# Kernel optimization log

Measured on AMD Instinct MI355X. Metric: run time of the kernel, lower is better.

Reference implementation:

```python
"""Hybrid bidirectional encoder trunk (DEPTH layers) applied to two request batches with shared weights.

Each layer (macaron + Griffin-style gated parallel mixers):
  h = x + 1/2 * SwiGLU_1(RMSNorm(x))
  u = RMSNorm(h);  [qA,kA,vA | qB,kB,vB | qC,kC,vC] = u @ w_in   (one combined projection)
  A: windowed GQA (+-128 tokens) with per-head sink logit, rotary, banded 128-blocks
  B: dilated sliding-window attention, head groups (128,1),(512,4),(2048,16), keys gathered by stride,
     group outputs weighted by their softmax denominators, rotary
  C: dense bidirectional GQA with per-head RMS-normalised q/k and 2-D axial rotary (row = t//GRID_W,
     col = t%GRID_W), swept in 128-query blocks
  branch_i = y_i @ w_branch[rows_i]  (each to D_MODEL);  g = sigmoid(u @ w_gate + b_gate) (3 per-channel gates)
  h = h + (sum_i g_i * branch_i) @ w_o
  x = h + 1/2 * SwiGLU_2(RMSNorm(h))
final RMSNorm.
Inputs: x_prompt (BATCH, SEQ, D_MODEL), x_sample (DEC_BATCH, DEC_SEQ, D_MODEL), per-layer weights stacked on axis 0.
Outputs: (y_prompt (BATCH, SEQ, D_MODEL), y_sample (DEC_BATCH, DEC_SEQ, D_MODEL)).
"""
import jax, jax.numpy as jnp
from jax import lax

D_MODEL = 2048
BATCH = 1
SEQ = 16384
DEPTH = 4
DEC_BATCH = 4
DEC_SEQ = 8192

HEAD_DIM = 128
A_Q_HEADS = 4
A_KV_HEADS = 2
A_HALF_WINDOW = 128
B_GROUPS = ((128, 1), (512, 4), (2048, 16))
B_HEADS_PER_GROUP = 2
B_HEADS = B_HEADS_PER_GROUP * len(B_GROUPS)
C_Q_HEADS = 6
C_KV_HEADS = 2
C_BLOCK = 128
GRID_W = 64
ROPE_THETA = 10000.0
D_FF = 5632
N_BRANCH = 3
NORM_EPS = 1e-6
MASK_VALUE = -1e30

A_Q = A_Q_HEADS * HEAD_DIM
A_KV = A_KV_HEADS * HEAD_DIM
B_W = B_HEADS * HEAD_DIM
C_Q = C_Q_HEADS * HEAD_DIM
C_KV = C_KV_HEADS * HEAD_DIM
A_WIDTH = A_Q + 2 * A_KV
B_WIDTH = 3 * B_W
C_WIDTH = C_Q + 2 * C_KV
IN_WIDTH = A_WIDTH + B_WIDTH + C_WIDTH


def rms_norm(x, g):
    xf = x.astype(jnp.float32)
    y = xf * lax.rsqrt(jnp.mean(xf * xf, axis=-1, keepdims=True) + NORM_EPS)
    return (y * g.astype(jnp.float32)).astype(x.dtype)


def rope_angles(pos, dim):
    inv = ROPE_THETA ** (-jnp.arange(0, dim, 2, dtype=jnp.float32) / dim)
    return pos.astype(jnp.float32)[:, None] * inv[None, :]


def apply_rope(x, ang):
    cos = jnp.cos(ang)[None, :, None, :]
    sin = jnp.sin(ang)[None, :, None, :]
    xf = x.astype(jnp.float32)
    x1, x2 = jnp.split(xf, 2, axis=-1)
    out = jnp.concatenate([x1 * cos - x2 * sin, x2 * cos + x1 * sin], axis=-1)
    return out.astype(x.dtype)


def apply_axial_rope(x, ang_row, ang_col):
    half = HEAD_DIM // 2
    return jnp.concatenate([apply_rope(x[..., :half], ang_row), apply_rope(x[..., half:], ang_col)], axis=-1)


def swiglu(x, w_in, w_out):
    gate, up = jnp.split(x @ w_in, 2, axis=-1)
    return (jax.nn.silu(gate) * up) @ w_out


def banded_attention(q, k, v, half_window, sink=None):
    """Bidirectional sliding-window attention, |i - j| <= half_window, in banded blocks.
    q (N, L, Hkv, G, Dh); k, v (N, L, Hkv, Dh); sink optional (Hkv, G) logits.
    Returns out (N, L, Hkv, G, Dh) and lse (N, L, Hkv, G) float32 (log softmax denominator)."""
    n, L, hkv, g, dh = q.shape
    blk = half_window
    nb = -(-L // blk)
    lp = nb * blk
    padq = lp - L
    qp = jnp.pad(q, ((0, 0), (0, padq), (0, 0), (0, 0), (0, 0)))
    kp = jnp.pad(k, ((0, 0), (blk, padq + blk), (0, 0), (0, 0)))
    vp = jnp.pad(v, ((0, 0), (blk, padq + blk), (0, 0), (0, 0)))
    qb = qp.reshape(n, nb, blk, hkv, g, dh)
    kb = kp.reshape(n, nb + 2, blk, hkv, dh)
    vb = vp.reshape(n, nb + 2, blk, hkv, dh)
    kw = jnp.concatenate([kb[:, :-2], kb[:, 1:-1], kb[:, 2:]], axis=2)
    vw = jnp.concatenate([vb[:, :-2], vb[:, 1:-1], vb[:, 2:]], axis=2)
    s = jnp.einsum('nbqhgd,nbkhd->nbhgqk', qb, kw, preferred_element_type=jnp.float32) * (dh ** -0.5)
    qpos = jnp.arange(nb)[:, None, None] * blk + jnp.arange(blk)[None, :, None]
    kpos = jnp.arange(nb)[:, None, None] * blk - blk + jnp.arange(3 * blk)[None, None, :]
    valid = (jnp.abs(qpos - kpos) <= half_window) & (kpos >= 0) & (kpos < L)
    s = jnp.where(valid[None, :, None, None], s, MASK_VALUE)
    lse = jax.nn.logsumexp(s, axis=-1)
    if sink is not None:
        lse = jnp.logaddexp(lse, sink.astype(jnp.float32)[None, None, :, :, None])
    p = jnp.exp(s - lse[..., None])
    out = jnp.einsum('nbhgqk,nbkhd->nbqhgd', p.astype(v.dtype), vw)
    out = out.reshape(n, lp, hkv, g, dh)[:, :L]
    lse = lse.transpose(0, 1, 4, 2, 3).reshape(n, lp, hkv, g)[:, :L]
    return out, lse


def mixer_a(q, k, v, sink, ang):
    b, s = q.shape[:2]
    q = apply_rope(q, ang)
    k = apply_rope(k, ang)
    q5 = q.reshape(b, s, A_KV_HEADS, A_Q_HEADS // A_KV_HEADS, HEAD_DIM)
    out, _ = banded_attention(q5, k, v, A_HALF_WINDOW, sink)
    return out.reshape(b, s, A_Q)


def mixer_b(q, k, v, ang):
    b, s = q.shape[:2]
    q = apply_rope(q, ang)
    k = apply_rope(k, ang)
    hpg = B_HEADS_PER_GROUP
    outs, lses = [], []
    for gi, (window, dil) in enumerate(B_GROUPS):
        sl = slice(gi * hpg, (gi + 1) * hpg)

        def to_residue(t):
            t = t[:, :, sl].reshape(b, s // dil, dil, hpg, HEAD_DIM).transpose(0, 2, 1, 3, 4)
            return t.reshape(b * dil, s // dil, hpg, HEAD_DIM)

        o, l = banded_attention(to_residue(q)[:, :, :, None], to_residue(k), to_residue(v), window // (2 * dil))
        o = o.reshape(b, dil, s // dil, hpg, HEAD_DIM).transpose(0, 2, 1, 3, 4).reshape(b, s, hpg, HEAD_DIM)
        l = l.reshape(b, dil, s // dil, hpg).transpose(0, 2, 1, 3).reshape(b, s, hpg)
        outs.append(o)
        lses.append(l)
    lse = jnp.stack(lses, axis=2)
    wts = jax.nn.softmax(lse, axis=2)
    o = jnp.stack(outs, axis=2) * wts[..., None].astype(q.dtype)
    return o.reshape(b, s, B_W)


def mixer_c(q, k, v, gq, gk, ang_row, ang_col):
    b, s = q.shape[:2]
    q = apply_axial_rope(rms_norm(q, gq), ang_row, ang_col)
    k = apply_axial_rope(rms_norm(k, gk), ang_row, ang_col)
    nb = s // C_BLOCK
    grp = C_Q_HEADS // C_KV_HEADS
    qblocks = q.reshape(b, nb, C_BLOCK, C_KV_HEADS, grp, HEAD_DIM).transpose(1, 0, 2, 3, 4, 5)
    scale = HEAD_DIM ** -0.5

    def attend(qblk):
        sc = jnp.einsum('bqhgd,bkhd->bhgqk', qblk, k, preferred_element_type=jnp.float32) * scale
        p = jax.nn.softmax(sc, axis=-1)
        return jnp.einsum('bhgqk,bkhd->bqhgd', p.astype(v.dtype), v)

    out = lax.map(attend, qblocks)
    return out.transpose(1, 0, 2, 3, 4, 5).reshape(b, s, C_Q)


def encoder_layer(x, g_ffn1, w_ffn1_in, w_ffn1_out, g_mix, w_in, a_sink, c_q_norm, c_k_norm,
                  w_branch, w_gate, b_gate, w_o, g_ffn2, w_ffn2_in, w_ffn2_out, ang, ang_row, ang_col):
    b, s, _ = x.shape
    h = x + 0.5 * swiglu(rms_norm(x, g_ffn1), w_ffn1_in, w_ffn1_out)
    u = rms_norm(h, g_mix)
    proj = u @ w_in
    o = 0
    def take(width, heads):
        return proj[..., o:o + width].reshape(b, s, heads, HEAD_DIM)
    qa = take(A_Q, A_Q_HEADS); o += A_Q
    ka = take(A_KV, A_KV_HEADS); o += A_KV
    va = take(A_KV, A_KV_HEADS); o += A_KV
    qb = take(B_W, B_HEADS); o += B_W
    kb = take(B_W, B_HEADS); o += B_W
    vb = take(B_W, B_HEADS); o += B_W
    qc = take(C_Q, C_Q_HEADS); o += C_Q
    kc = take(C_KV, C_KV_HEADS); o += C_KV
    vc = take(C_KV, C_KV_HEADS)
    ya = mixer_a(qa, ka, va, a_sink, ang)
    yb = mixer_b(qb, kb, vb, ang)
    yc = mixer_c(qc, kc, vc, c_q_norm, c_k_norm, ang_row, ang_col)
    br_a = ya @ w_branch[:A_Q]
    br_b = yb @ w_branch[A_Q:A_Q + B_W]
    br_c = yc @ w_branch[A_Q + B_W:]
    gates = jax.nn.sigmoid(u @ w_gate + b_gate).reshape(b, s, N_BRANCH, D_MODEL)
    merged = gates[:, :, 0] * br_a + gates[:, :, 1] * br_b + gates[:, :, 2] * br_c
    h = h + merged @ w_o
    return h + 0.5 * swiglu(rms_norm(h, g_ffn2), w_ffn2_in, w_ffn2_out)


def run_trunk(x, g_ffn1, w_ffn1_in, w_ffn1_out, g_mix, w_in, a_sink, c_q_norm, c_k_norm,
              w_branch, w_gate, b_gate, w_o, g_ffn2, w_ffn2_in, w_ffn2_out, g_final):
    s = x.shape[1]
    pos = jnp.arange(s)
    ang = rope_angles(pos, HEAD_DIM)
    rows = s // GRID_W
    row_id = jnp.repeat(jnp.arange(rows), GRID_W)
    col_id = jnp.tile(jnp.arange(GRID_W), rows)
    ang_row = rope_angles(row_id, HEAD_DIM // 2)
    ang_col = rope_angles(col_id, HEAD_DIM // 2)
    for l in range(DEPTH):
        x = encoder_layer(x, g_ffn1[l], w_ffn1_in[l], w_ffn1_out[l], g_mix[l], w_in[l], a_sink[l],
                          c_q_norm[l], c_k_norm[l], w_branch[l], w_gate[l], b_gate[l], w_o[l],
                          g_ffn2[l], w_ffn2_in[l], w_ffn2_out[l], ang, ang_row, ang_col)
    return rms_norm(x, g_final)


def setup_inputs(seed: int = 0) -> dict:
    key = jax.random.key(seed)
    ks = jax.random.split(key, 24)
    f32 = jnp.float32

    def nrm(k, shape, fan):
        return jax.random.normal(k, shape, f32) * (fan ** -0.5)

    def gain(k, shape):
        return 1.0 + 0.02 * jax.random.normal(k, shape, f32)

    w_branch = jnp.concatenate([
        nrm(ks[10], (DEPTH, A_Q, D_MODEL), A_Q),
        nrm(ks[11], (DEPTH, B_W, D_MODEL), B_W),
        nrm(ks[12], (DEPTH, C_Q, D_MODEL), C_Q)], axis=1)
    return {
        "x_prompt": jax.random.normal(ks[0], (BATCH, SEQ, D_MODEL), f32),
        "x_sample": jax.random.normal(ks[1], (DEC_BATCH, DEC_SEQ, D_MODEL), f32),
        "g_ffn1": gain(ks[2], (DEPTH, D_MODEL)),
        "w_ffn1_in": nrm(ks[3], (DEPTH, D_MODEL, 2 * D_FF), D_MODEL),
        "w_ffn1_out": nrm(ks[4], (DEPTH, D_FF, D_MODEL), D_FF),
        "g_mix": gain(ks[5], (DEPTH, D_MODEL)),
        "w_in": nrm(ks[6], (DEPTH, D_MODEL, IN_WIDTH), D_MODEL),
        "a_sink": 0.1 * jax.random.normal(ks[7], (DEPTH, A_KV_HEADS, A_Q_HEADS // A_KV_HEADS), f32),
        "c_q_norm": gain(ks[8], (DEPTH, HEAD_DIM)),
        "c_k_norm": gain(ks[9], (DEPTH, HEAD_DIM)),
        "w_branch": w_branch,
        "w_gate": nrm(ks[13], (DEPTH, D_MODEL, N_BRANCH * D_MODEL), D_MODEL),
        "b_gate": 0.1 * jax.random.normal(ks[14], (DEPTH, N_BRANCH * D_MODEL), f32),
        "w_o": nrm(ks[15], (DEPTH, D_MODEL, D_MODEL), D_MODEL),
        "g_ffn2": gain(ks[16], (DEPTH, D_MODEL)),
        "w_ffn2_in": nrm(ks[17], (DEPTH, D_MODEL, 2 * D_FF), D_MODEL),
        "w_ffn2_out": nrm(ks[18], (DEPTH, D_FF, D_MODEL), D_FF),
        "g_final": gain(ks[19], (D_MODEL,)),
    }


def reference(x_prompt, x_sample, g_ffn1, w_ffn1_in, w_ffn1_out, g_mix, w_in, a_sink, c_q_norm, c_k_norm,
              w_branch, w_gate, b_gate, w_o, g_ffn2, w_ffn2_in, w_ffn2_out, g_final):
    y_prompt = run_trunk(x_prompt, g_ffn1, w_ffn1_in, w_ffn1_out, g_mix, w_in, a_sink, c_q_norm, c_k_norm,
                         w_branch, w_gate, b_gate, w_o, g_ffn2, w_ffn2_in, w_ffn2_out, g_final)
    y_sample = run_trunk(x_sample, g_ffn1, w_ffn1_in, w_ffn1_out, g_mix, w_in, a_sink, c_q_norm, c_k_norm,
                         w_branch, w_gate, b_gate, w_o, g_ffn2, w_ffn2_in, w_ffn2_out, g_final)
    return (y_prompt, y_sample)
```

## Files before the change

### kernel.hip

```cpp
#include <hip/hip_runtime.h>
#include <cstdio>
#include <cstdint>
#define PROBE_MODE 3
#ifndef REP_MASK
#define REP_MASK 0
#endif

#define LAS __attribute__((address_space(3)))
#define GAS __attribute__((address_space(1)))
typedef unsigned short bf16_t;
typedef short bf16x8 __attribute__((ext_vector_type(8)));
typedef short s16x4 __attribute__((ext_vector_type(4)));
typedef float f32x2 __attribute__((ext_vector_type(2)));
typedef float f32x4 __attribute__((ext_vector_type(4)));
typedef float f32x16 __attribute__((ext_vector_type(16)));
typedef unsigned u32x2 __attribute__((ext_vector_type(2)));
typedef unsigned u32x4 __attribute__((ext_vector_type(4)));

constexpr int DM = 2048, DFF = 5632, DEPTH = 4, NSTEP = 2 * DEPTH;
constexpr int S_P = 16384, S_S = 8192;
constexpr int M = 49152;
constexpr int INW = 4608, GATEW = 6144, PGW = INW + GATEW, NFF2 = 2 * DFF;
constexpr int COL_QA = 0, COL_KA = 512, COL_VA = 768, COL_QB = 1024, COL_KB = 1792, COL_VB = 2560, COL_QC = 3328, COL_KC = 4096, COL_VC = 4352;
constexpr int YCOL_A = 0, YCOL_B = 512, YCOL_C = 1280;
constexpr float NORM_EPS = 1e-6f;

__device__ __forceinline__ unsigned cvt_pk_bf16(float lo, float hi) { unsigned r; asm volatile("v_cvt_pk_bf16_f32 %0, %1, %2" : "=v"(r) : "v"(lo), "v"(hi)); return r; }
__device__ __forceinline__ float bf_lo(unsigned w) { return __uint_as_float(w << 16); }
__device__ __forceinline__ float bf_hi(unsigned w) { return __uint_as_float(w & 0xffff0000u); }
__device__ __forceinline__ unsigned f2bf(float f) { unsigned u = __float_as_uint(f); return (u + 0x7fffu + ((u >> 16) & 1u)) >> 16; }
__device__ __forceinline__ unsigned pk2(float lo, float hi) { return f2bf(lo) | (f2bf(hi) << 16); }

namespace pg8 {
constexpr int BM = 256, BK = 64, HALF = 128, HTB = HALF * BK * 2, STAGE_BYTES = 8 * HTB, NXCD = 8;
__host__ __device__ __forceinline__ int lds_byte(int r, int c) { const int st = (r >> 4) * 2 + (c >> 5), rr = r & 15, cc = c & 31, ob = rr * 64 + cc * 2; return st * 1024 + (ob ^ (((ob >> 9) & 1) << 5)); }
__host__ __device__ __forceinline__ void stage_rc(int b, int& R, int& C) { const int st = b / 1024, sb = b % 1024, swz = sb ^ (((sb >> 9) & 1) << 5); R = (st >> 1) * 16 + swz / 64; C = (st & 1) * 32 + (swz % 64) / 2; }
__host__ __device__ __forceinline__ int perm32(int rho) { const int n = rho >> 4, i = rho & 15; return 8 * (i >> 2) + 4 * n + (i & 3); }

struct Unit { int pm, pn, k0, nt, seg; };
struct StaticOrder {
    int nM, nN, nwg, G, c, WGM;
    __device__ void init(int M_, int N_, int G_, int c_, int wgm) { nM = M_ / BM; nN = N_ / BM; nwg = nM * nN; G = G_; c = c_; WGM = wgm; }
    __device__ bool next(int i, int& pm, int& pn) const {
        const long L = (long)i * G + c; if (L >= nwg) return false;
        int wgid = (int)L; { const int q = nwg / NXCD, r = nwg % NXCD, xcd = wgid % NXCD, off = wgid / NXCD; wgid = (xcd < r ? xcd * (q + 1) : r * (q + 1) + (xcd - r) * q) + off; }
        const int nig = WGM * nN, gid = wgid / nig, fm = gid * WGM, gsz = (nM - fm) < WGM ? (nM - fm) : WGM;
        pm = fm + ((wgid % nig) % gsz); pn = (wgid % nig) / gsz; return true;
    }
};
struct PlainSched { StaticOrder so; int nt;
    __device__ __forceinline__ bool next(int i, Unit& u) const { u.k0 = 0; u.nt = nt; u.seg = 0; return so.next(i, u.pm, u.pn); } };
struct ChainSched { StaticOrder so;
    __device__ __forceinline__ bool next(int i, Unit& u) const { const int t = i / 3, sg = i - 3 * t; u.seg = sg; u.k0 = sg == 0 ? 0 : (sg == 1 ? 512 : 1280); u.nt = sg == 0 ? 8 : 12; return so.next(t, u.pm, u.pn); } };

typedef f32x4 Acc[2][2][4][2];

struct EpiSwiglu { static constexpr bool PERM = true, CHAIN = false; bf16_t* O;
    __device__ __forceinline__ void operator()(Acc& acc, const Unit& u, int wr, int wc, int fr, int fq) const {
        const int row0 = u.pm * BM + wr * 64 + fr, col0 = u.pn * HALF + wc * 32 + 8 * fq;
#pragma unroll
        for (int ai = 0; ai < 2; ++ai)
#pragma unroll
            for (int m = 0; m < 4; ++m) { bf16_t* rowp = O + (size_t)(row0 + ai * HALF + m * 16) * DFF + col0; float v[8];
#pragma unroll
                for (int n = 0; n < 2; ++n)
#pragma unroll
                    for (int j = 0; j < 4; ++j) { const float g = acc[ai][0][m][n][j], up = acc[ai][1][m][n][j];
                        const float e = __builtin_amdgcn_exp2f(g * -1.4426950408889634f); v[4 * n + j] = g * up * __builtin_amdgcn_rcpf(1.0f + e); }
                u32x4 w; w.x = cvt_pk_bf16(v[0], v[1]); w.y = cvt_pk_bf16(v[2], v[3]); w.z = cvt_pk_bf16(v[4], v[5]); w.w = cvt_pk_bf16(v[6], v[7]);
                *(u32x4*)rowp = w; }
    }
};
__device__ __forceinline__ f32x4 dpp_xor1(f32x4 v) { f32x4 r;
#pragma unroll
    for (int j = 0; j < 4; ++j) r[j] = __int_as_float(__builtin_amdgcn_mov_dpp(__float_as_int(v[j]), 0xB1, 0xF, 0xF, true));
    return r; }
struct EpiResid { static constexpr bool PERM = false, CHAIN = false; const float* r0; const float* r1; int split; float* out; float alpha; int mode; float* scratch;
    __device__ __forceinline__ void operator()(Acc& acc, const Unit& u, int wr, int wc, int fr, int fq) const {
        if (REP_MASK && mode == 1) return;
        const int rowt = u.pm * BM; const float* rb = rowt < split ? r0 + (size_t)rowt * DM : r1 + (size_t)(rowt - split) * DM;
        const int odd = fr & 1;
        const int rloc = wr * 64 + (fr & ~1), col0 = u.pn * BM + wc * 32 + 4 * fq + 16 * odd; float* ob = out + (size_t)rowt * DM;
#pragma unroll
        for (int ai = 0; ai < 2; ++ai) {
            f32x4 r[4][2][2];
#pragma unroll
            for (int m = 0; m < 4; ++m) { const size_t off = (size_t)(rloc + ai * HALF + m * 16) * DM + col0;
#pragma unroll
                for (int bj = 0; bj < 2; ++bj)
#pragma unroll
                    for (int x = 0; x < 2; ++x) r[m][bj][x] = *(const f32x4*)(rb + off + bj * HALF + (size_t)x * DM); }
#pragma unroll
            for (int m = 0; m < 4; ++m) { const size_t off = (size_t)(rloc + ai * HALF + m * 16) * DM + col0;
#pragma unroll
                for (int bj = 0; bj < 2; ++bj) { const f32x4 a0 = acc[ai][bj][m][0], a1 = acc[ai][bj][m][1];
                    const f32x4 rcv = dpp_xor1(odd ? a0 : a1);
                    const f32x4 vx = odd ? rcv : a0, vy = odd ? a1 : rcv;
                    *(f32x4*)(ob + off + bj * HALF) = r[m][bj][0] + vx * alpha; *(f32x4*)(ob + off + bj * HALF + DM) = r[m][bj][1] + vy * alpha; } }
            asm volatile("" ::: "memory"); }
    }
};
struct EpiProjGate { static constexpr bool PERM = true, CHAIN = false; bf16_t* proj; bf16_t* gates; const float* bias;
    __device__ __forceinline__ void operator()(Acc& acc, const Unit& u, int wr, int wc, int fr, int fq) const {
        const int row0 = u.pm * BM + wr * 64 + fr; const bool isg = u.pn >= INW / BM;
        const int col0 = (isg ? (u.pn - INW / BM) * BM : u.pn * BM) + wc * 32 + 8 * fq;
        bf16_t* base = isg ? gates : proj; const int ldc = isg ? GATEW : INW;
        f32x4 bv[2][2];
#pragma unroll
        for (int bj = 0; bj < 2; ++bj)
#pragma unroll
            for (int n = 0; n < 2; ++n) bv[bj][n] = isg ? *(const f32x4*)(bias + col0 + bj * HALF + 4 * n) : (f32x4){0.f, 0.f, 0.f, 0.f};
#pragma unroll
        for (int ai = 0; ai < 2; ++ai)
#pragma unroll
            for (int m = 0; m < 4; ++m) { bf16_t* rowp = base + (size_t)(row0 + ai * HALF + m * 16) * ldc + col0;
#pragma unroll
                for (int bj = 0; bj < 2; ++bj) { f32x4 v0 = acc[ai][bj][m][0] + bv[bj][0], v1 = acc[ai][bj][m][1] + bv[bj][1];
                    if (isg) {
#pragma unroll
                        for (int j = 0; j < 4; ++j) { v0[j] = __builtin_amdgcn_rcpf(1.0f + __builtin_amdgcn_exp2f(v0[j] * -1.4426950408889634f)); v1[j] = __builtin_amdgcn_rcpf(1.0f + __builtin_amdgcn_exp2f(v1[j] * -1.4426950408889634f)); } }
                    u32x4 w; w.x = cvt_pk_bf16(v0[0], v0[1]); w.y = cvt_pk_bf16(v0[2], v0[3]); w.z = cvt_pk_bf16(v1[0], v1[1]); w.w = cvt_pk_bf16(v1[2], v1[3]);
                    *(u32x4*)(rowp + bj * HALF) = w; } }
    }
};
struct EpiBranch { static constexpr bool PERM = true, CHAIN = true; const bf16_t* gates; bf16_t* O;
    __device__ __forceinline__ void operator()(Acc& acc, const Unit& u, int wr, int wc, int fr, int fq) const {
        const int row0 = u.pm * BM + wr * 64 + fr, col0 = u.pn * BM + wc * 32 + 8 * fq; const int seg = u.seg;
        const int no = seg == 0 ? 0 : (seg == 1 ? DM : 2 * DM), dofs = seg == 2 ? 2 * DM : no + DM;
#pragma unroll
        for (int ai = 0; ai < 2; ++ai) {
            u32x4 gn[4][2], gd[4][2];
#pragma unroll
            for (int m = 0; m < 4; ++m)
#pragma unroll
                for (int bj = 0; bj < 2; ++bj) { const bf16_t* gp = gates + (size_t)(row0 + ai * HALF + m * 16) * GATEW + col0 + bj * HALF;
                    gn[m][bj] = *(const u32x4*)(gp + no); if (seg != 2) gd[m][bj] = *(const u32x4*)(gp + dofs); else gd[m][bj] = (u32x4){0u, 0u, 0u, 0u}; }
#pragma unroll
            for (int m = 0; m < 4; ++m) { const size_t row = (size_t)(row0 + ai * HALF + m * 16);
#pragma unroll
                for (int bj = 0; bj < 2; ++bj) { const u32x4 a = gn[m][bj]; float s[8];
                    s[0] = bf_lo(a.x); s[1] = bf_hi(a.x); s[2] = bf_lo(a.y); s[3] = bf_hi(a.y); s[4] = bf_lo(a.z); s[5] = bf_hi(a.z); s[6] = bf_lo(a.w); s[7] = bf_hi(a.w);
                    if (seg != 2) { const u32x4 b = gd[m][bj]; float d[8];
                        d[0] = bf_lo(b.x); d[1] = bf_hi(b.x); d[2] = bf_lo(b.y); d[3] = bf_hi(b.y); d[4] = bf_lo(b.z); d[5] = bf_hi(b.z); d[6] = bf_lo(b.w); d[7] = bf_hi(b.w);
#pragma unroll
                        for (int j = 0; j < 8; ++j) s[j] = s[j] * __builtin_amdgcn_rcpf(fmaxf(d[j], 1e-30f));
                    }
#pragma unroll
                    for (int j = 0; j < 4; ++j) { acc[ai][bj][m][0][j] *= s[j]; acc[ai][bj][m][1][j] *= s[4 + j]; }
                    if (seg == 2) { const f32x4 v0 = acc[ai][bj][m][0], v1 = acc[ai][bj][m][1];
                        u32x4 w; w.x = cvt_pk_bf16(v0[0], v0[1]); w.y = cvt_pk_bf16(v0[2], v0[3]); w.z = cvt_pk_bf16(v1[0], v1[1]); w.w = cvt_pk_bf16(v1[2], v1[3]);
                        *(u32x4*)(O + row * DM + col0 + bj * HALF) = w; } } }
            asm volatile("" ::: "memory"); }
    }
};

template <class Epi, class Sched>
__device__ __forceinline__ void gemm_phase(LAS unsigned char* lds, const bf16_t* Ag, const bf16_t* Btg, const int Kp, const Sched& S, const Epi& E) {
    int tid = threadIdx.x; asm volatile("" : "+v"(tid));
    const int wid = __builtin_amdgcn_readfirstlane(tid >> 6), lane = tid & 63, wr = wid >> 2, wc = wid & 3, fr = lane & 15, fq = lane >> 4;
    unsigned voffA[2], voffB[2];
#pragma unroll
    for (int i = 0; i < 2; ++i) { int R, C; stage_rc(tid * 16 + i * 8192, R, C); const int Rb = Epi::PERM ? ((R & ~31) + perm32(R & 31)) : R;
        voffA[i] = (unsigned)(R * Kp + C) * 2u; voffB[i] = (unsigned)(Rb * Kp + C) * 2u; }
    const size_t kstep = (size_t)(BK * 2);
    const size_t hstep = (size_t)HALF * Kp * 2;
    const size_t tstep = 2 * hstep;
    const unsigned ldsw = (unsigned)wid * 1024u;
    const int aoff = lds_byte(wr * 64 + fr, fq * 8), boff = lds_byte(wc * 32 + fr, fq * 8);
#define PG8_SA(b, h) (((b) * 2 + (h)) * HTB)
#define PG8_SB(b, h) ((4 + (b) * 2 + (h)) * HTB)
#define PG8_STAGE(bufoff, gbase, voff) do { _Pragma("unroll") for (int _i = 0; _i < 2; ++_i) \
        __builtin_amdgcn_global_load_lds((const unsigned*)((const char*)(gbase) + (voff)[_i]), (LAS unsigned*)(lds + (bufoff) + ldsw + _i * 8192), 16, 0, 0); } while (0)
#define PG8_LDA(dst, b, h) do { _Pragma("unroll") for (int m = 0; m < 4; ++m) _Pragma("unroll") for (int k = 0; k < 2; ++k) dst[m][k] = *(const LAS bf16x8*)(lds + PG8_SA(b, h) + aoff + m * 2048 + k * 1024); } while (0)
#define PG8_LDB(dst, b, h) do { _Pragma("unroll") for (int n = 0; n < 2; ++n) _Pragma("unroll") for (int k = 0; k < 2; ++k) dst[n][k] = *(const LAS bf16x8*)(lds + PG8_SB(b, h) + boff + n * 2048 + k * 1024); } while (0)
#define PG8_MMA(ai, bj, At, Bt) do { __builtin_amdgcn_s_setprio(1); _Pragma("unroll") for (int m = 0; m < 4; ++m) _Pragma("unroll") for (int n = 0; n < 2; ++n) _Pragma("unroll") for (int k = 0; k < 2; ++k) \
        acc[ai][bj][m][n] = __builtin_amdgcn_mfma_f32_16x16x32_bf16(Bt[n][k], At[m][k], acc[ai][bj][m][n], 0, 0, 0); __builtin_amdgcn_s_setprio(0); } while (0)
#define PG8_WAIT_V(n) asm volatile("s_waitcnt vmcnt(" #n ")" ::: "memory")
#define PG8_WAIT_L(n) asm volatile("s_waitcnt lgkmcnt(" #n ")" ::: "memory")
#define PG8_BAR __builtin_amdgcn_s_barrier()
#define PG8_SCHED __builtin_amdgcn_sched_barrier(0)
    Unit cur, nxt; int ui = 0;
    if (!S.next(0, cur)) return;
    Acc acc;
#pragma unroll
    for (int a = 0; a < 2; ++a)
#pragma unroll
        for (int b = 0; b < 2; ++b)
#pragma unroll
            for (int m = 0; m < 4; ++m)
#pragma unroll
                for (int n = 0; n < 2; ++n) acc[a][b][m][n] = (f32x4){0.f, 0.f, 0.f, 0.f};
    bf16x8 At[4][2], B0[2][2], B1[2][2];
    const char* cA = (const char*)Ag + (size_t)cur.pm * tstep + (size_t)cur.k0 * 2; const char* cB = (const char*)Btg + (size_t)cur.pn * tstep + (size_t)cur.k0 * 2;
    PG8_STAGE(PG8_SB(0, 0), cB, voffB); PG8_STAGE(PG8_SB(0, 1), cB + hstep, voffB); PG8_STAGE(PG8_SA(0, 0), cA, voffA); PG8_STAGE(PG8_SA(0, 1), cA + hstep, voffA);
    if (wr == 1) PG8_BAR;
    PG8_WAIT_V(2); PG8_BAR;
    PG8_STAGE(PG8_SB(1, 0), cB + kstep, voffB); PG8_STAGE(PG8_SA(1, 0), cA + kstep, voffA); PG8_STAGE(PG8_SB(1, 1), cB + hstep + kstep, voffB);
    PG8_WAIT_V(6); PG8_BAR;
    for (;;) {
        const bool has_next = S.next(ui + 1, nxt);
        const char* nA = has_next ? (const char*)Ag + (size_t)nxt.pm * tstep + (size_t)nxt.k0 * 2 : cA; const char* nB = has_next ? (const char*)Btg + (size_t)nxt.pn * tstep + (size_t)nxt.k0 * 2 : cB;
        const int nt = cur.nt;
        for (int t = 0; t < nt; t += 2) {
            const bool last = (t == nt - 2);
            const char* a1 = cA + (size_t)(t + 1) * kstep;
            const char* a2 = last ? nA : cA + (size_t)(t + 2) * kstep; const char* b2 = last ? nB : cB + (size_t)(t + 2) * kstep;
            const char* a3 = a2 + kstep; const char* b3 = b2 + kstep;
            PG8_LDB(B0, 0, 0); PG8_LDB(B1, 0, 1); PG8_SCHED; PG8_LDA(At, 0, 0); PG8_STAGE(PG8_SA(1, 1), a1 + hstep, voffA);
            PG8_WAIT_V(8); PG8_WAIT_L(0); PG8_BAR; PG8_MMA(0, 0, At, B0); PG8_MMA(0, 1, At, B1); PG8_BAR; PG8_SCHED;
            PG8_LDA(At, 0, 1); PG8_STAGE(PG8_SB(0, 0), b2, voffB); PG8_STAGE(PG8_SB(0, 1), b2 + hstep, voffB); PG8_STAGE(PG8_SA(0, 0), a2, voffA);
            PG8_WAIT_V(8); PG8_WAIT_L(0); PG8_BAR; PG8_MMA(1, 0, At, B0); PG8_MMA(1, 1, At, B1); PG8_BAR; PG8_SCHED;
            PG8_LDB(B0, 1, 0); PG8_LDB(B1, 1, 1); PG8_SCHED; PG8_LDA(At, 1, 0); PG8_STAGE(PG8_SA(0, 1), a2 + hstep, voffA);
            PG8_WAIT_V(8); PG8_WAIT_L(0); PG8_BAR; PG8_MMA(0, 0, At, B0); PG8_MMA(0, 1, At, B1); PG8_BAR; PG8_SCHED;
            PG8_LDA(At, 1, 1); PG8_STAGE(PG8_SB(1, 0), b3, voffB); PG8_STAGE(PG8_SB(1, 1), b3 + hstep, voffB); PG8_STAGE(PG8_SA(1, 0), a3, voffA);
            PG8_WAIT_V(8); PG8_WAIT_L(0); PG8_BAR; PG8_MMA(1, 0, At, B0); PG8_MMA(1, 1, At, B1); PG8_BAR; PG8_SCHED;
        }
        if (wr == 0) PG8_BAR;
        E(acc, cur, wr, wc, fr, fq);
        if (!has_next) break;
        if (!Epi::CHAIN || cur.seg == 2) {
#pragma unroll
            for (int a = 0; a < 2; ++a)
#pragma unroll
                for (int b = 0; b < 2; ++b)
#pragma unroll
                    for (int m = 0; m < 4; ++m)
#pragma unroll
                        for (int n = 0; n < 2; ++n) acc[a][b][m][n] = (f32x4){0.f, 0.f, 0.f, 0.f};
        }
        cur = nxt; cA = nA; cB = nB; ++ui;
        if (wr == 1) PG8_BAR;
    }
    PG8_WAIT_V(0);
    PG8_BAR;
#undef PG8_SA
#undef PG8_SB
#undef PG8_STAGE
#undef PG8_LDA
#undef PG8_LDB
#undef PG8_MMA
#undef PG8_WAIT_V
#undef PG8_WAIT_L
#undef PG8_BAR
#undef PG8_SCHED
}
}

namespace att {
constexpr int D = 128, NW = 8, QBLK = 32, KVBLK = 64;
constexpr float SCALE = 0.088388347648318440f;
constexpr float THR = 8.f;
constexpr size_t SHM_V = KVBLK * D * 2, SHM_K = KVBLK * D * 2, SHM_ATTN = 2 * SHM_V + 2 * SHM_K + NW * 64 * 4;
#define KSWZ(row, colB) ((row) * 256 + ((colB) ^ (((row) & 7) << 4)))
#define SBAR() __builtin_amdgcn_sched_barrier(0)
__device__ __forceinline__ int crow(int r, int hi) { return (r & 3) + 8 * (r >> 2) + 4 * hi; }
__device__ __forceinline__ unsigned cvtpk(float lo, float hi) { unsigned r; asm volatile("v_cvt_pk_bf16_f32 %0, %1, %2" : "=v"(r) : "v"(lo), "v"(hi)); return r; }

__device__ __forceinline__ void partialSM(f32x16& p0, f32x16& p1, float& m_reg, float& mn, float& alpha) {
  constexpr float C = SCALE * 1.4426950408889634f;
  float pmax = p0[0];
#pragma unroll
  for (int r = 1; r < 16; ++r) pmax = fmaxf(pmax, p0[r]);
#pragma unroll
  for (int r = 0; r < 16; ++r) pmax = fmaxf(pmax, p1[r]);
  { auto rr = __builtin_amdgcn_permlane32_swap(__float_as_uint(pmax), __float_as_uint(pmax), false, false);
    pmax = fmaxf(__uint_as_float(rr[0]), __uint_as_float(rr[1])); }
  if (__builtin_expect(__all(pmax - m_reg <= THR / SCALE), 1)) { mn = m_reg; alpha = 1.f; }
  else { mn = fmaxf(m_reg, pmax); alpha = __builtin_amdgcn_exp2f((m_reg - mn) * C); m_reg = mn; }
  float mnC = -mn * C;
#pragma unroll
  for (int r = 0; r < 16; ++r) p0[r] = fmaf(p0[r], C, mnC);
#pragma unroll
  for (int r = 0; r < 16; ++r) p1[r] = fmaf(p1[r], C, mnC);
#pragma unroll
  for (int r = 0; r < 16; ++r) p0[r] = __builtin_amdgcn_exp2f(p0[r]);
}
__device__ __forceinline__ void finishSM(f32x16& p0, f32x16& p1, float alpha, float& l_reg, bf16x8& pa0, bf16x8& pa1, bf16x8& pa2, bf16x8& pa3) {
#pragma unroll
  for (int r = 0; r < 16; ++r) p1[r] = __builtin_amdgcn_exp2f(p1[r]);
  float ps = 0;
#pragma unroll
  for (int r = 0; r < 16; ++r) ps += p0[r];
#pragma unroll
  for (int r = 0; r < 16; ++r) ps += p1[r];
  { auto rr = __builtin_amdgcn_permlane32_swap(__float_as_uint(ps), __float_as_uint(ps), false, false);
    ps = __uint_as_float(rr[0]) + __uint_as_float(rr[1]); }
  l_reg = l_reg * alpha + ps;
#define PK4(P, BASE, OUT) do { unsigned a0 = cvtpk(P[BASE + 0], P[BASE + 1]), a1 = cvtpk(P[BASE + 2], P[BASE + 3]);   \
    unsigned b0 = cvtpk(P[BASE + 4], P[BASE + 5]), b1 = cvtpk(P[BASE + 6], P[BASE + 7]);                              \
    auto r0 = __builtin_amdgcn_permlane32_swap(a0, b0, false, false); auto r1 = __builtin_amdgcn_permlane32_swap(a1, b1, false, false); \
    u32x4 w = {r0[0], r1[0], r0[1], r1[1]}; OUT = *reinterpret_cast<bf16x8*>(&w); } while (0)
  PK4(p0, 0, pa0); PK4(p0, 8, pa1); PK4(p1, 0, pa2); PK4(p1, 8, pa3);
#undef PK4
}
__device__ __forceinline__ void qkt(f32x16& p0, f32x16& p1, const char* Ks, const bf16x8* qr, int r32, int hi) {
  p0 = f32x16{}; p1 = f32x16{};
#pragma unroll
  for (int d0 = 0; d0 < 8; ++d0) { int cb = (d0 * 16 + hi * 8) * 2;
    bf16x8 b0 = *reinterpret_cast<const bf16x8*>(Ks + KSWZ(r32, cb));
    bf16x8 b1 = *reinterpret_cast<const bf16x8*>(Ks + KSWZ(32 + r32, cb));
    p0 = __builtin_amdgcn_mfma_f32_32x32x16_bf16(b0, qr[d0], p0, 0, 0, 0);
    p1 = __builtin_amdgcn_mfma_f32_32x32x16_bf16(b1, qr[d0], p1, 0, 0, 0); }
}
__device__ __forceinline__ int v_st(int k, int c) { const int kk = (k & ~0xC) | ((k & 4) << 1) | ((k & 8) >> 1); return ((kk >> 3) * 4 + (c >> 5)) * 512 + ((kk & 7) * 32 + (c & 31)) * 2; }
__device__ __forceinline__ int v_rd_base(int lane) { return ((lane & 3) << 3) | (((lane >> 2) & 3) << 6) | (((lane >> 4) & 1) << 5) | (((lane >> 5) & 1) << 8); }
constexpr int v_rd_off(int d0, int ks, int half) { return d0 * 512 + ks * 4096 + half * 2048; }
template <int OFF> __device__ __forceinline__ s16x4 tr_read(int vb) {
  s16x4 r; asm volatile("ds_read_b64_tr_b16 %0, %1 offset:%2" : "=&v"(r) : "v"(vb), "i"(OFF) : "memory"); return r;
}
template <int D0> __device__ __forceinline__ void pv_one(f32x16& od, int vb, bf16x8 pa0, bf16x8 pa1, bf16x8 pa2, bf16x8 pa3) {
  const s16x4 l0 = tr_read<v_rd_off(D0, 0, 0)>(vb), h0 = tr_read<v_rd_off(D0, 0, 1)>(vb), l1 = tr_read<v_rd_off(D0, 1, 0)>(vb), h1 = tr_read<v_rd_off(D0, 1, 1)>(vb);
  const s16x4 l2 = tr_read<v_rd_off(D0, 2, 0)>(vb), h2 = tr_read<v_rd_off(D0, 2, 1)>(vb), l3 = tr_read<v_rd_off(D0, 3, 0)>(vb), h3 = tr_read<v_rd_off(D0, 3, 1)>(vb);
  asm volatile("s_waitcnt lgkmcnt(0)" ::: "memory"); SBAR();
#define PK(L, H) (bf16x8){L[0], L[1], L[2], L[3], H[0], H[1], H[2], H[3]}
  od = __builtin_amdgcn_mfma_f32_32x32x16_bf16(pa0, PK(l0, h0), od, 0, 0, 0);
  od = __builtin_amdgcn_mfma_f32_32x32x16_bf16(pa1, PK(l1, h1), od, 0, 0, 0);
  od = __builtin_amdgcn_mfma_f32_32x32x16_bf16(pa2, PK(l2, h2), od, 0, 0, 0);
  od = __builtin_amdgcn_mfma_f32_32x32x16_bf16(pa3, PK(l3, h3), od, 0, 0, 0);
#undef PK
}
__device__ __forceinline__ void pv_d0(f32x16* o, int vb, bf16x8 pa0, bf16x8 pa1, bf16x8 pa2, bf16x8 pa3) {
  pv_one<0>(o[0], vb, pa0, pa1, pa2, pa3); pv_one<1>(o[1], vb, pa0, pa1, pa2, pa3); pv_one<2>(o[2], vb, pa0, pa1, pa2, pa3); pv_one<3>(o[3], vb, pa0, pa1, pa2, pa3);
}
__device__ __forceinline__ void bmask(f32x16& p0, f32x16& p1, int dq0, int kj0, int hw, int L) {
  const float ninf = -__builtin_inff();
#pragma unroll
  for (int r = 0; r < 16; ++r) { const int c = (r & 3) + 8 * (r >> 2);
    const bool ok0 = ((unsigned)(dq0 + c + hw) <= (unsigned)(2 * hw)) && ((unsigned)(kj0 + c) < (unsigned)L);
    const bool ok1 = ((unsigned)(dq0 + c + 32 + hw) <= (unsigned)(2 * hw)) && ((unsigned)(kj0 + c + 32) < (unsigned)L);
    p0[r] = ok0 ? p0[r] : ninf; p1[r] = ok1 ? p1[r] : ninf; }
}
struct Band { int i0, L, hw, tlo; float m0, l0; float* lse; long lse_ld; };

template <bool BAND>
__device__ __forceinline__ void attn_body(const bf16_t* __restrict__ Qb, const bf16_t* __restrict__ Kh, const bf16_t* __restrict__ Vh, bf16_t* __restrict__ Ob,
                                          const long ldq, const long ldk, const long ldo, const int NT, const Band bd, char* lds) {
  int tid = threadIdx.x; asm volatile("" : "+v"(tid));
  const int wid = tid >> 6, lane = tid & 63, r32 = lane & 31, hi = lane >> 5;
  char* V_lds = lds; char* K_lds = lds + 2 * SHM_V;
  float* ws = (float*)(lds + 2 * SHM_V + 2 * SHM_K) + wid * 64; float* li_l = ws; float* al_l = ws + 32;
  float m_reg = BAND ? bd.m0 : -1e30f, l_reg = BAND ? bd.l0 : 0.f; f32x16 o[4] = {}; bf16x8 qr[8];
  const bf16_t* Qw = Qb + (long)(wid * QBLK + r32) * ldq + hi * 8;
#pragma unroll
  for (int d0 = 0; d0 < 8; ++d0) qr[d0] = *reinterpret_cast<const bf16x8*>(Qw + d0 * 16);
  const int sr = tid >> 4, sc = (tid & 15) * 8, vst0 = v_st(sr, sc), vst1 = v_st(32 + sr, sc);
  const int vb0 = (int)(uintptr_t)V_lds + v_rd_base(lane);
  const int qi = BAND ? bd.i0 + wid * QBLK + r32 : 0;
  struct { bf16x8 vs0, vs1, ks0, ks1; } sr_[2];
#define KROW(k) (BAND ? (long)min(max((k), 0), bd.L - 1) : (long)(k))
#define SLOAD(i, jt) do { const int k0_ = (BAND ? bd.tlo + (jt) : (jt)) * KVBLK; const long ra_ = KROW(k0_ + sr) * ldk + sc, rb_ = KROW(k0_ + 32 + sr) * ldk + sc; \
    sr_[i].vs0 = *reinterpret_cast<const bf16x8*>(Vh + ra_); sr_[i].vs1 = *reinterpret_cast<const bf16x8*>(Vh + rb_); \
    sr_[i].ks0 = *reinterpret_cast<const bf16x8*>(Kh + ra_); sr_[i].ks1 = *reinterpret_cast<const bf16x8*>(Kh + rb_); } while (0)
#define SWRITE(b, i) do { *(bf16x8*)(V_lds + (b) * SHM_V + vst0) = sr_[i].vs0;          \
    *(bf16x8*)(V_lds + (b) * SHM_V + vst1) = sr_[i].vs1; int kc = sc * 2;               \
    *(bf16x8*)(K_lds + (b) * SHM_K + KSWZ(sr, kc)) = sr_[i].ks0;                       \
    *(bf16x8*)(K_lds + (b) * SHM_K + KSWZ(32 + sr, kc)) = sr_[i].ks1; } while (0)
#define SWAIT() asm volatile("s_waitcnt vmcnt(4)" ::: "memory")
#define RESC(a) do { if (__any((a) < 1.f)) { if (hi == 0) al_l[r32] = (a); asm volatile("s_waitcnt lgkmcnt(0)" ::: "memory"); \
    _Pragma("unroll") for (int d = 0; d < 4; ++d) _Pragma("unroll") for (int r = 0; r < 16; ++r) o[d][r] *= al_l[crow(r, hi)]; } } while (0)
#define BMASK(P0, P1, jt) do { if (BAND) { const int kt_ = (bd.tlo + (jt)) * KVBLK + 4 * hi; bmask(P0, P1, kt_ - qi, kt_, bd.hw, bd.L); } } while (0)
  f32x16 pA0, pA1, pB0, pB1; float mnA, mnB, alA, alB; bf16x8 pa0, pa1, pa2, pa3;
  constexpr int SE = 0, SO = 1;
  SLOAD(SE, 0); asm volatile("s_waitcnt vmcnt(0)" ::: "memory"); SWRITE(0, SE); __syncthreads();
  qkt(pA0, pA1, K_lds, qr, r32, hi); BMASK(pA0, pA1, 0); partialSM(pA0, pA1, m_reg, mnA, alA);
  SLOAD(SO, 1); if (2 < NT) SLOAD(SE, 2);
  SWAIT(); SWRITE(1, SO); __syncthreads();
  for (int j = 1; j + 1 < NT; j += 2) {
    SBAR(); qkt(pB0, pB1, K_lds + SHM_K, qr, r32, hi);
    finishSM(pA0, pA1, alA, l_reg, pa0, pa1, pa2, pa3); SBAR();
    SLOAD(SO, j + 2); SBAR();
    pv_d0(o, vb0, pa0, pa1, pa2, pa3); BMASK(pB0, pB1, j); partialSM(pB0, pB1, m_reg, mnB, alB);
    __syncthreads(); SWAIT(); SWRITE(0, SE);
    RESC(alB); __syncthreads();
    SBAR(); qkt(pA0, pA1, K_lds, qr, r32, hi);
    finishSM(pB0, pB1, alB, l_reg, pa0, pa1, pa2, pa3); SBAR();
    if (j + 3 < NT) SLOAD(SE, j + 3); SBAR();
    pv_d0(o, vb0 + (int)SHM_V, pa0, pa1, pa2, pa3); BMASK(pA0, pA1, j + 1); partialSM(pA0, pA1, m_reg, mnA, alA);
    __syncthreads(); SWAIT(); SWRITE(1, SO);
    RESC(alA); __syncthreads();
  }
  SBAR(); qkt(pB0, pB1, K_lds + SHM_K, qr, r32, hi);
  finishSM(pA0, pA1, alA, l_reg, pa0, pa1, pa2, pa3); SBAR();
  pv_d0(o, vb0, pa0, pa1, pa2, pa3); BMASK(pB0, pB1, NT - 1); partialSM(pB0, pB1, m_reg, mnB, alB);
  __syncthreads(); RESC(alB);
  finishSM(pB0, pB1, alB, l_reg, pa0, pa1, pa2, pa3); SBAR();
  pv_d0(o, vb0 + (int)SHM_V, pa0, pa1, pa2, pa3);
  if (hi == 0) li_l[r32] = l_reg; asm volatile("s_waitcnt lgkmcnt(0)" ::: "memory");
  float rli[16];
#pragma unroll
  for (int r = 0; r < 16; ++r) rli[r] = __builtin_amdgcn_rcpf(li_l[crow(r, hi)]);
  bf16_t* Ow = Ob + (long)(wid * QBLK) * ldo;
  const int odd = lane & 1;
#pragma unroll
  for (int r = 0; r < 16; r += 2) { const long orow = crow(r, hi) + odd;
#pragma unroll
    for (int d0 = 0; d0 < 4; ++d0) { const float a = o[d0][r] * rli[r], b = o[d0][r + 1] * rli[r + 1];
      const float snd = odd ? a : b;
      const float rcv = __int_as_float(__builtin_amdgcn_mov_dpp(__float_as_int(snd), 0xB1, 0xF, 0xF, true));
      const unsigned pk = odd ? cvtpk(rcv, b) : cvtpk(a, rcv);
      *(unsigned*)(Ow + orow * ldo + d0 * 32 + (r32 & ~1)) = pk; } }
  if (BAND) { if (bd.lse != nullptr && hi == 0) bd.lse[(long)(wid * QBLK + r32) * bd.lse_ld] = m_reg * SCALE + __logf(l_reg); }
  __syncthreads();
#undef KROW
#undef SLOAD
#undef SWRITE
#undef SWAIT
#undef RESC
#undef BMASK
}
}

constexpr size_t MiB = 1u << 20;
constexpr size_t WS_CTL = 0, CTL_ZERO_BYTES = 1 * MiB;
constexpr size_t WS_ROPE = 1 * MiB;
constexpr size_t WS_ROPEX = 9 * MiB;
constexpr size_t WS_LSE = 10 * MiB;
constexpr size_t WS_W = 12 * MiB;
constexpr size_t WO_F1IN = 0, WO_F1OUT = WO_F1IN + (size_t)NFF2 * DM * 2, WO_PG = WO_F1OUT + (size_t)DM * DFF * 2, WO_BR = WO_PG + (size_t)PGW * DM * 2,
                 WO_WO = WO_BR + (size_t)DM * DM * 2, WO_F2IN = WO_WO + (size_t)DM * DM * 2, WO_F2OUT = WO_F2IN + (size_t)NFF2 * DM * 2, W_BYTES = WO_F2OUT + (size_t)DM * DFF * 2;
constexpr size_t WS_U = WS_W + ((W_BYTES + MiB - 1) / MiB) * MiB;
constexpr size_t WS_Y = WS_U + (size_t)M * DM * 2;
constexpr size_t WS_BIG = WS_Y + (size_t)M * DM * 2;
constexpr size_t WS_PROJ = WS_BIG, WS_GATES = WS_BIG + (size_t)M * INW * 2;
constexpr size_t WS_END = WS_GATES + (size_t)M * GATEW * 2;
static_assert((size_t)M * DFF * 2 <= WS_END - WS_BIG, "act fits the overlay");
constexpr int CW_BAR = 4096;

constexpr int RING_OFF = 0, RING_BYTES = 131072;
constexpr int LDSCTL_OFF = RING_BYTES, MISC_OFF = LDSCTL_OFF + 320;
constexpr int LDS_BYTES = 147456;
constexpr int NWAVES = 8;

typedef GAS unsigned gu32;
#define RLX_AGENT __ATOMIC_RELAXED, __HIP_MEMORY_SCOPE_AGENT
#define LDS_WAIT() asm volatile("s_waitcnt lgkmcnt(0)" ::: "memory")

#define XB_TMO      128
#define XB_XCNT(j)  (256  + 64 * (j))
#define XB_XSUB(j)  (1280 + 64 * (j))
#define XB_XGEN(j)  (2304 + 64 * (j))
#define XB_TOP      3328
#define XB_TOPGEN   3392
#define XCD_BAR_WORDS 3456
#define XB_SPIN_CAP (1u << 22)
__device__ __forceinline__ unsigned xb_ld(unsigned* p)              { return __hip_atomic_load(p, __ATOMIC_RELAXED, __HIP_MEMORY_SCOPE_AGENT); }
__device__ __forceinline__ unsigned xb_add(unsigned* p, unsigned v) { return __hip_atomic_fetch_add(p, v, __ATOMIC_RELAXED, __HIP_MEMORY_SCOPE_AGENT); }
__device__ __forceinline__ unsigned xb_xcc_id() { return (unsigned)__builtin_amdgcn_s_getreg((3 << 11) | 20) & 0xFu; }
#define XB_SPIN(cond, bar) do { unsigned _sp = 0; while (cond) { __builtin_amdgcn_s_sleep(1); \
    if ((++_sp & 255u) == 0u) { if (xb_ld(&(bar)[XB_TMO])) break; if (_sp > XB_SPIN_CAP) { atomicAdd(&(bar)[XB_TMO], 1u); break; } } } } while (0)
struct XcdBarrier { unsigned* bar; unsigned x; volatile LAS unsigned* st; };
__device__ __forceinline__ XcdBarrier xcd_barrier_post(unsigned* bar, volatile LAS unsigned* st) {
    XcdBarrier b; b.bar = bar; b.x = xb_xcc_id(); b.st = st;
    if (threadIdx.x == 0) (void)xb_add(&bar[XB_XCNT(b.x)], 1u);
    return b;
}
__device__ __forceinline__ void xcd_barrier_complete(unsigned* bar, unsigned x, unsigned& nloc, unsigned& nx) {
    const unsigned G = gridDim.x * gridDim.y * gridDim.z;
    unsigned sum, cnt, mine, sp = 0u;
    for (;;) {
        sum = 0u; cnt = 0u; mine = 0u;
#pragma unroll
        for (unsigned j = 0; j < 16; ++j) { const unsigned c = xb_ld(&bar[XB_XCNT(j)]); sum += c; cnt += (c > 0u) ? 1u : 0u; mine = (j == x) ? c : mine; }
        if (sum == G) break;
        __builtin_amdgcn_s_sleep(1);
        if ((++sp & 255u) == 0u) { if (xb_ld(&bar[XB_TMO])) break; if (sp > XB_SPIN_CAP) { atomicAdd(&bar[XB_TMO], 1u); break; } }
    }
    nloc = mine > 0u ? mine : 1u; nx = cnt > 0u ? cnt : 1u;
}
__device__ __forceinline__ void xcd_barrier(const XcdBarrier& b) {
    asm volatile("s_waitcnt vmcnt(0)" ::: "memory");
    __syncthreads();
    if (threadIdx.x == 0) {
        unsigned* bar = b.bar;
        __builtin_amdgcn_s_waitcnt(0);
        unsigned nloc = b.st[0], nx = b.st[1];
        if (nloc == 0u) { xcd_barrier_complete(bar, b.x, nloc, nx); b.st[0] = nloc; b.st[1] = nx; }
        const unsigned old = xb_add(&bar[XB_XSUB(b.x)], 1u);
        const unsigned gen = old / nloc;
        if (old + 1u == (gen + 1u) * nloc) {
            __builtin_amdgcn_fence(__ATOMIC_RELEASE, "agent");
            asm volatile("s_waitcnt vmcnt(0)" ::: "memory");
            const unsigned og = xb_add(&bar[XB_TOP], 1u);
            const unsigned tg = og / nx;
            if (og + 1u == (tg + 1u) * nx) xb_add(&bar[XB_TOPGEN], 1u);
            else XB_SPIN(xb_ld(&bar[XB_TOPGEN]) == tg, bar);
            __builtin_amdgcn_fence(__ATOMIC_ACQUIRE, "agent");
            xb_add(&bar[XB_XGEN(b.x)], 1u);
            asm volatile("s_waitcnt vmcnt(0)" ::: "memory");
        } else {
            XB_SPIN(xb_ld(&bar[XB_XGEN(b.x)]) == gen, bar);
            __builtin_amdgcn_fence(__ATOMIC_ACQUIRE, "agent");
            asm volatile("s_waitcnt vmcnt(0)" ::: "memory");
        }
    }
    __syncthreads();
}

__device__ __forceinline__ float wave_sum(float v) {
#pragma unroll
    for (int o = 1; o < 64; o <<= 1) v += __shfl_xor(v, o);
    return v;
}
__device__ __forceinline__ void transpose_item(const float* W, int K, int N, bf16_t* WT, int k0, int n0, int drow, LAS float* scr, int lane) {
#pragma unroll 8
    for (int i = 0; i < 32; ++i) { const int kk = 2 * i + (lane >> 5); scr[kk * 33 + (lane & 31)] = W[(size_t)(k0 + kk) * N + n0 + (lane & 31)]; }
    LDS_WAIT(); asm volatile("" ::: "memory");
    const int c = lane & 7;
#pragma unroll
    for (int j = 0; j < 4; ++j) { const int n = (lane >> 3) + 8 * j; const LAS float* s = scr + (8 * c) * 33 + n;
        u32x4 o; o.x = pk2(s[0 * 33], s[1 * 33]); o.y = pk2(s[2 * 33], s[3 * 33]); o.z = pk2(s[4 * 33], s[5 * 33]); o.w = pk2(s[6 * 33], s[7 * 33]);
        *(GAS u32x4*)(WT + (size_t)(drow + n) * K + k0 + 8 * c) = o; }
    LDS_WAIT(); asm volatile("" ::: "memory");
}
__device__ __forceinline__ void sincos_d(double a, float& s, float& c) {
    const double q = rint(a * 0.63661977236758134308);
    double y = fma(-q, 1.5707963267948966192, a); y = fma(-q, 6.123233995736766e-17, y);
    const double y2 = y * y;
    double sp = 1.0 / 6227020800.0; sp = fma(sp, y2, -1.0 / 39916800.0); sp = fma(sp, y2, 1.0 / 362880.0); sp = fma(sp, y2, -1.0 / 5040.0); sp = fma(sp, y2, 1.0 / 120.0); sp = fma(sp, y2, -1.0 / 6.0); sp = fma(sp, y2, 1.0);
    const double sy = y * sp;
    double cp = -1.0 / 87178291200.0; cp = fma(cp, y2, 1.0 / 479001600.0); cp = fma(cp, y2, -1.0 / 3628800.0); cp = fma(cp, y2, 1.0 / 40320.0); cp = fma(cp, y2, -1.0 / 720.0); cp = fma(cp, y2, 1.0 / 24.0); cp = fma(cp, y2, -0.5); cp = fma(cp, y2, 1.0);
    const int k = (int)q & 3;
    const double ss = (k & 1) ? cp : sy, cc = (k & 1) ? sy : cp;
    s = (float)((k & 2) ? -ss : ss); c = (float)(((k + 1) & 2) ? -cc : cc);
}

struct Args { const float* in[18]; float* out; unsigned char* ws; int ph_lo, ph_hi; };
constexpr int PH_PER_STEP = 10, PH_FINAL = NSTEP * PH_PER_STEP, PH_END = PH_FINAL + 1;

__global__ void __launch_bounds__(NWAVES * 64, 2) fwd_kernel(Args args) {
    extern __shared__ __attribute__((aligned(16))) unsigned char lds[];
    LAS unsigned char* ldsl = (LAS unsigned char*)lds;
    volatile LAS unsigned* MISC = (volatile LAS unsigned*)(ldsl + MISC_OFF);
    const int G = gridDim.x; const int bx = blockIdx.x;
    const int vcu = (G % 8 == 0) ? (bx % 8) * (G / 8) + bx / 8 : bx;
    unsigned char* ws = args.ws;
    gu32* ctl = (gu32*)(ws + WS_CTL);
    for (int u = threadIdx.x; u < (LDS_BYTES - LDSCTL_OFF) / 4; u += NWAVES * 64) ((LAS unsigned*)(ldsl + LDSCTL_OFF))[u] = 0u;
    __syncthreads();
    const int lo = args.ph_lo, hi = args.ph_hi;
    const bool one_launch = (hi - lo) > 1;
    XcdBarrier bar; bar.bar = (unsigned*)(ctl + CW_BAR); bar.x = 0; bar.st = nullptr;
    if (one_launch) bar = xcd_barrier_post((unsigned*)(ctl + CW_BAR), MISC + 8);
    bool first = true;
#ifndef PH_MASK
#define PH_MASK 0xFFFF
#endif
#define PHASE_BEGIN(p) if (((PH_MASK >> ((p) == PH_FINAL ? 10 : (p) % PH_PER_STEP)) & 1) && lo <= (p) && (p) < hi) { if (!first) xcd_barrier(bar); first = false; \
    for (int rep_ = 0; rep_ <= ((REP_MASK >> ((p) == PH_FINAL ? 10 : (p) % PH_PER_STEP)) & 1); ++rep_) {
#define PHASE_END } }

    const float* xp = args.in[0]; const float* xs = args.in[1];
    float* out = args.out;
    f32x2* rope = (f32x2*)(ws + WS_ROPE); f32x2* ropex = (f32x2*)(ws + WS_ROPEX);
    float* lseb = (float*)(ws + WS_LSE);
    bf16_t* U = (bf16_t*)(ws + WS_U); bf16_t* Y = (bf16_t*)(ws + WS_Y);
    bf16_t* ACT = (bf16_t*)(ws + WS_BIG); bf16_t* PROJ = (bf16_t*)(ws + WS_PROJ); bf16_t* GATES = (bf16_t*)(ws + WS_GATES);
    bf16_t* Wb = (bf16_t*)(ws + WS_W);
    const int NGW = G * NWAVES;
#define LOCAL_IDS int tid = threadIdx.x; asm volatile("" : "+v"(tid)); const int lane = tid & 63, wave = __builtin_amdgcn_readfirstlane(tid >> 6), gw = vcu * NWAVES + wave; (void)lane; (void)gw;

    if (lo == 0) {
        int tid = threadIdx.x; asm volatile("" : "+v"(tid));
        const int gt = vcu * NWAVES * 64 + tid, NGT = G * NWAVES * 64;
        for (int e = gt; e < S_P * 64 + 256 * 32; e += NGT) {
            const bool ax = e >= S_P * 64; const int ee = ax ? e - S_P * 64 : e; const int pos = ax ? ee >> 5 : ee >> 6, i = ax ? ee & 31 : ee & 63;
            const double base = ax ? 0.7498942093324559 : 0.8659643233600653; double inv = 1.0; double bp = base; int ii = i;
            for (int b = 0; b < 6; ++b) { if (ii & 1) inv *= bp; bp *= bp; ii >>= 1; }
            float sn, cs; sincos_d((double)pos * inv, sn, cs);
            (ax ? ropex : rope)[ee] = (f32x2){cs, sn};
        }
    }
    for (int s = 0; s < NSTEP; ++s) {
        const int l = s >> 1, which = s & 1, pb = s * PH_PER_STEP;
        PHASE_BEGIN(pb + 0)
            LOCAL_IDS
            if (which == 0) {
                LAS float* scr = (LAS float*)(ldsl + RING_OFF + wave * 16384);
                constexpr int I_FIN = (DM / 64) * (NFF2 / 32), I_FOUT = (DFF / 64) * (DM / 32), I_IN = (DM / 64) * (INW / 32), I_GT = (DM / 64) * (GATEW / 32), I_SQ = (DM / 64) * (DM / 32);
                constexpr int NITEMS = 2 * I_FIN + 2 * I_FOUT + I_IN + I_GT + 2 * I_SQ;
                const float* w_f1in = args.in[3] + (size_t)l * DM * NFF2; const float* w_f1out = args.in[4] + (size_t)l * DFF * DM;
                const float* w_in = args.in[6] + (size_t)l * DM * INW; const float* w_br = args.in[10] + (size_t)l * DM * DM;
                const float* w_gt = args.in[11] + (size_t)l * DM * GATEW; const float* w_o = args.in[13] + (size_t)l * DM * DM;
                const float* w_f2in = args.in[15] + (size_t)l * DM * NFF2; const float* w_f2out = args.in[16] + (size_t)l * DFF * DM;
                for (int it = gw; it < NITEMS; it += NGW) {
                    int r = it;
                    if (r < 2 * I_FIN) { const bool sec = r >= I_FIN; if (sec) r -= I_FIN; const int nblk = NFF2 / 32, kb = r / nblk, nb = r % nblk, n0 = nb * 32;
                        const int half = n0 >= DFF ? 1 : 0, rem = n0 - half * DFF, drow = (rem >> 7) * 256 + half * 128 + (rem & 127);
                        transpose_item(sec ? w_f2in : w_f1in, DM, NFF2, (bf16_t*)((char*)Wb + (sec ? WO_F2IN : WO_F1IN)), kb * 64, n0, drow, scr, lane); continue; }
                    r -= 2 * I_FIN;
                    if (r < 2 * I_FOUT) { const bool sec = r >= I_FOUT; if (sec) r -= I_FOUT; const int nblk = DM / 32, kb = r / nblk, nb = r % nblk;
                        transpose_item(sec ? w_f2out : w_f1out, DFF, DM, (bf16_t*)((char*)Wb + (sec ? WO_F2OUT : WO_F1OUT)), kb * 64, nb * 32, nb * 32, scr, lane); continue; }
                    r -= 2 * I_FOUT;
                    if (r < I_IN) { const int nblk = INW / 32, kb = r / nblk, nb = r % nblk;
                        transpose_item(w_in, DM, INW, (bf16_t*)((char*)Wb + WO_PG), kb * 64, nb * 32, nb * 32, scr, lane); continue; }
                    r -= I_IN;
                    if (r < I_GT) { const int nblk = GATEW / 32, kb = r / nblk, nb = r % nblk;
                        transpose_item(w_gt, DM, GATEW, (bf16_t*)((char*)Wb + WO_PG), kb * 64, nb * 32, INW + nb * 32, scr, lane); continue; }
                    r -= I_GT;
                    { const bool sec = r >= I_SQ; if (sec) r -= I_SQ; const int nblk = DM / 32, kb = r / nblk, nb = r % nblk;
                        transpose_item(sec ? w_o : w_br, DM, DM, (bf16_t*)((char*)Wb + (sec ? WO_WO : WO_BR)), kb * 64, nb * 32, nb * 32, scr, lane); }
                }
            }
            {
                const float* g = (which == 0 ? args.in[2] : args.in[14]) + (size_t)l * DM;
                f32x4 gv[8];
#pragma unroll
                for (int j = 0; j < 8; ++j) gv[j] = ((const f32x4*)g)[lane + 64 * j];
                for (int m = gw; m < M; m += NGW) {
                    const float* xrow = (s == 0) ? (m < S_P ? xp + (size_t)m * DM : xs + (size_t)(m - S_P) * DM) : out + (size_t)m * DM;
                    const GAS f32x4* xr = (const GAS f32x4*)xrow + lane; f32x4 v[8]; float ss = 0.f;
#pragma unroll
                    for (int j = 0; j < 8; ++j) { v[j] = xr[64 * j]; ss += (v[j].x * v[j].x + v[j].y * v[j].y) + (v[j].z * v[j].z + v[j].w * v[j].w); }
                    const float rstd = 1.0f / sqrtf(wave_sum(ss) * (1.0f / DM) + NORM_EPS);
                    GAS u32x2* o8 = (GAS u32x2*)(U + (size_t)m * DM) + lane;
#pragma unroll
                    for (int j = 0; j < 8; ++j) { const f32x4 y = v[j] * rstd * gv[j]; o8[64 * j] = (u32x2){cvt_pk_bf16(y.x, y.y), cvt_pk_bf16(y.z, y.w)}; }
                }
            }
        PHASE_END
        PHASE_BEGIN(pb + 1)
            pg8::PlainSched S; S.so.init(M, NFF2, G, bx, 8); S.nt = DM / 64;
            pg8::EpiSwiglu E{ACT};
            pg8::gemm_phase<pg8::EpiSwiglu, pg8::PlainSched>(ldsl + RING_OFF, U, (const bf16_t*)((char*)Wb + (which ? WO_F2IN : WO_F1IN)), DM, S, E);
        PHASE_END
        PHASE_BEGIN(pb + 2)
            pg8::PlainSched S; S.so.init(M, DM, G, bx, 4); S.nt = DFF / 64;
            pg8::EpiResid E{s == 0 ? xp : out, s == 0 ? xs : out + (size_t)S_P * DM, S_P, out, rep_ == ((REP_MASK >> 2) & 1) ? 0.5f : 0.f, rep_ == ((REP_MASK >> 2) & 1) ? 0 : PROBE_MODE, (float*)(ws + WS_BIG)};
            pg8::gemm_phase<pg8::EpiResid, pg8::PlainSched>(ldsl + RING_OFF, ACT, (const bf16_t*)((char*)Wb + (which ? WO_F2OUT : WO_F1OUT)), DFF, S, E);
        PHASE_END
        if (which == 0) {
        PHASE_BEGIN(pb + 3)
            LOCAL_IDS
            const float* g = args.in[5] + (size_t)l * DM;
            f32x4 gv[8];
#pragma unroll
            for (int j = 0; j < 8; ++j) gv[j] = ((const f32x4*)g)[lane + 64 * j];
            for (int m = gw; m < M; m += NGW) {
                const GAS f32x4* xr = (const GAS f32x4*)(out + (size_t)m * DM) + lane; f32x4 v[8]; float ss = 0.f;
#pragma unroll
                for (int j = 0; j < 8; ++j) { v[j] = xr[64 * j]; ss += (v[j].x * v[j].x + v[j].y * v[j].y) + (v[j].z * v[j].z + v[j].w * v[j].w); }
                const float rstd = 1.0f / sqrtf(wave_sum(ss) * (1.0f / DM) + NORM_EPS);
                GAS u32x2* o8 = (GAS u32x2*)(U + (size_t)m * DM) + lane;
#pragma unroll
                for (int j = 0; j < 8; ++j) { const f32x4 y = v[j] * rstd * gv[j]; o8[64 * j] = (u32x2){cvt_pk_bf16(y.x, y.y), cvt_pk_bf16(y.z, y.w)}; }
            }
        PHASE_END
        PHASE_BEGIN(pb + 4)
            pg8::PlainSched S; S.so.init(M, PGW, G, bx, 8); S.nt = DM / 64;
            pg8::EpiProjGate E{PROJ, GATES, args.in[12] + (size_t)l * GATEW};
            pg8::gemm_phase<pg8::EpiProjGate, pg8::PlainSched>(ldsl + RING_OFF, U, (const bf16_t*)((char*)Wb + WO_PG), DM, S, E);
        PHASE_END
        PHASE_BEGIN(pb + 5)
            LOCAL_IDS
            const float* gq = args.in[8] + (size_t)l * 128; const float* gk = args.in[9] + (size_t)l * 128;
            const int e1x = (lane >> 5) * 64 + (lane & 31), e2x = e1x + 32;
            const float gq1 = gq[e1x], gq2 = gq[e2x], gk1 = gk[e1x], gk2 = gk[e2x];
            const float pz = rep_ == ((REP_MASK >> 5) & 1) ? 1.f : 0.f, pk = 1.f - pz;
            for (int m = gw; m < M; m += NGW) {
                const int pos = m < S_P ? m : (m & (S_S - 1));
                const f32x2 cs = rope[pos * 64 + lane];
                const int idx = (lane >> 5) ? (pos & 63) : (pos >> 6);
                const f32x2 cx = ropex[idx * 32 + (lane & 31)];
                bf16_t* row = PROJ + (size_t)m * INW;
#pragma unroll 6
                for (int hh = 0; hh < 18; ++hh) {
                    bf16_t* hp = row + (hh < 6 ? hh * 128 : COL_QB + (hh - 6) * 128);
                    const float x1 = __uint_as_float((unsigned)hp[lane] << 16), x2 = __uint_as_float((unsigned)hp[lane + 64] << 16);
                    hp[lane] = (bf16_t)f2bf(REP_MASK ? pk * x1 + pz * (x1 * cs.x - x2 * cs.y) : x1 * cs.x - x2 * cs.y); hp[lane + 64] = (bf16_t)f2bf(REP_MASK ? pk * x2 + pz * (x2 * cs.x + x1 * cs.y) : x2 * cs.x + x1 * cs.y);
                }
#pragma unroll 4
                for (int hh = 0; hh < 8; ++hh) {
                    bf16_t* hp = row + COL_QC + hh * 128;
                    const float x1 = __uint_as_float((unsigned)hp[e1x] << 16), x2 = __uint_as_float((unsigned)hp[e2x] << 16);
                    const float rstd = 1.0f / sqrtf(wave_sum(x1 * x1 + x2 * x2) * (1.0f / 128.0f) + NORM_EPS);
                    const float y1 = x1 * rstd * (hh < 6 ? gq1 : gk1), y2 = x2 * rstd * (hh < 6 ? gq2 : gk2);
                    hp[e1x] = (bf16_t)f2bf(REP_MASK ? pk * x1 + pz * (y1 * cx.x - y2 * cx.y) : y1 * cx.x - y2 * cx.y); hp[e2x] = (bf16_t)f2bf(REP_MASK ? pk * x2 + pz * (y2 * cx.x + y1 * cx.y) : y2 * cx.x + y1 * cx.y);
                }
            }
        PHASE_END
        PHASE_BEGIN(pb + 6)
            char* alds = (char*)lds + RING_OFF;
            att::Band nob{0, 0, 0, 0, -1e30f, 0.f, nullptr, 0};
            for (int v = vcu; v < 256; v += G) {
                const bool pr = v < 128;
                const int nun = pr ? 3 : 6, x = (v - 128) >> 5, qb = pr ? (v & 63) : (v & 31);
                for (int r6 = 0; r6 < nun; ++r6) {
                    const int pair = x * 2 + r6 / 3, sq = pair >> 1, kvh = pr ? (v >> 6) : (pair & 1), h = kvh * 3 + (r6 % 3);
                    const size_t sb = pr ? 0 : (size_t)S_P + (size_t)sq * S_S, r0 = sb + (size_t)qb * 256;
                    att::attn_body<false>(PROJ + r0 * INW + COL_QC + h * 128, PROJ + sb * INW + COL_KC + kvh * 128, PROJ + sb * INW + COL_VC + kvh * 128, Y + r0 * DM + YCOL_C + h * 128, INW, INW, DM, pr ? S_P / 64 : S_S / 64, nob, alds);
                }
            }
            const float* sink = args.in[7] + (size_t)l * 4;
            for (int u = vcu; u < 768 + 1152; u += G) {
                const bool isA = u < 768; const int ub = u - 768;
                const int hh = isA ? (u & 3) : ub % 6, blk = isA ? (u >> 2) : ub / 6, dil = isA ? 1 : (hh < 2 ? 1 : (hh < 4 ? 4 : 16));
                const int R0 = blk * 256; const int sb = R0 < S_P ? 0 : S_P + ((R0 - S_P) / S_S) * S_S, Ls = R0 < S_P ? S_P : S_S;
                const int bis = (R0 - sb) / 256, L = Ls / dil, nbr = L / 256, res = bis / nbr, i0 = (bis - res * nbr) * 256;
                const size_t t0 = (size_t)sb + res + (size_t)i0 * dil;
                att::Band bd; bd.i0 = i0; bd.L = L; bd.hw = isA ? 128 : 64; bd.tlo = i0 / 64 - (isA ? 2 : 1); bd.m0 = isA ? sink[hh] * (1.0f / att::SCALE) : -1e30f; bd.l0 = isA ? 1.0f : 0.f;
                bd.lse = isA ? nullptr : lseb + t0 * 8 + hh; bd.lse_ld = (long)8 * dil;
                const bf16_t* pb_ = PROJ + ((size_t)sb + res) * INW;
                const int cq = isA ? COL_QA + hh * 128 : COL_QB + hh * 128, ck = isA ? COL_KA + (hh >> 1) * 128 : COL_KB + hh * 128, cv = isA ? COL_VA + (hh >> 1) * 128 : COL_VB + hh * 128;
                att::attn_body<true>(PROJ + t0 * INW + cq, pb_ + ck, pb_ + cv, Y + t0 * DM + (isA ? YCOL_A : YCOL_B) + hh * 128, (long)INW * dil, (long)INW * dil, (long)DM * dil, isA ? 8 : 6, bd, alds);
            }
        PHASE_END
        PHASE_BEGIN(pb + 7)
            LOCAL_IDS
            for (int m = gw; m < M; m += NGW) {
                const float* lp = lseb + (size_t)m * 8;
                const f32x4 l03 = *(const f32x4*)lp; const f32x2 l45 = *(const f32x2*)(lp + 4);
                const int j = lane >> 5;
                const float a = j ? l03.y : l03.x, b = j ? l03.w : l03.z, c = j ? l45.y : l45.x, mx = fmaxf(a, fmaxf(b, c));
                const float ea = __expf(a - mx), eb = __expf(b - mx), ec = __expf(c - mx), inv = 1.0f / (ea + eb + ec);
                const float w0 = ea * inv, w1 = eb * inv, w2 = ec * inv;
                GAS u32x2* yp = (GAS u32x2*)(Y + (size_t)m * DM + YCOL_B);
#pragma unroll
                for (int k = 0; k < 3; ++k) { const int uu = lane + 64 * k;
                    float sc = k == 0 ? w0 : (k == 1 ? w1 : w2); if (REP_MASK && rep_ != ((REP_MASK >> 7) & 1)) sc = 1.0f;
                    const u32x2 v = yp[uu]; yp[uu] = (u32x2){cvt_pk_bf16(bf_lo(v.x) * sc, bf_hi(v.x) * sc), cvt_pk_bf16(bf_lo(v.y) * sc, bf_hi(v.y) * sc)}; }
            }
        PHASE_END
        PHASE_BEGIN(pb + 8)
            pg8::ChainSched S; S.so.init(M, DM, G, bx, 4);
            pg8::EpiBranch E{GATES, U};
            pg8::gemm_phase<pg8::EpiBranch, pg8::ChainSched>(ldsl + RING_OFF, Y, (const bf16_t*)((char*)Wb + WO_BR), DM, S, E);
        PHASE_END
        PHASE_BEGIN(pb + 9)
            pg8::PlainSched S; S.so.init(M, DM, G, bx, 4); S.nt = DM / 64;
            pg8::EpiResid E{out, out + (size_t)S_P * DM, S_P, out, rep_ == ((REP_MASK >> 9) & 1) ? 1.0f : 0.f, rep_ == ((REP_MASK >> 9) & 1) ? 0 : PROBE_MODE, (float*)(ws + WS_BIG)};
            pg8::gemm_phase<pg8::EpiResid, pg8::PlainSched>(ldsl + RING_OFF, U, (const bf16_t*)((char*)Wb + WO_WO), DM, S, E);
        PHASE_END
        }
    }
    PHASE_BEGIN(PH_FINAL)
        LOCAL_IDS
        const float* g = args.in[17];
        f32x4 gv[8];
#pragma unroll
        for (int j = 0; j < 8; ++j) gv[j] = ((const f32x4*)g)[lane + 64 * j];
        for (int m = gw; m < M; m += NGW) {
            GAS f32x4* xr = (GAS f32x4*)(out + (size_t)m * DM) + lane; f32x4 v[8]; float ss = 0.f;
#pragma unroll
            for (int j = 0; j < 8; ++j) { v[j] = xr[64 * j]; ss += (v[j].x * v[j].x + v[j].y * v[j].y) + (v[j].z * v[j].z + v[j].w * v[j].w); }
            const float rstd = 1.0f / sqrtf(wave_sum(ss) * (1.0f / DM) + NORM_EPS);
#pragma unroll
            for (int j = 0; j < 8; ++j) xr[64 * j] = v[j] * rstd * gv[j];
        }
    PHASE_END
#undef PHASE_BEGIN
#undef PHASE_END
}

#ifndef N_LAUNCH_MODE
#define N_LAUNCH_MODE 1
#endif
extern "C" void kernel_launch(void* const* d_in, const int* in_sizes, int n_in, void* d_out, int out_size, void* d_ws, size_t ws_size, hipStream_t stream) {
    static int grid = 0;
    if (grid == 0) {
        if (n_in != 18 || out_size != M * DM || ws_size < WS_END) { fprintf(stderr, "kernel_launch: unexpected shapes: n_in %d out %d ws %zu (need %zu)\n", n_in, out_size, ws_size, (size_t)WS_END); grid = -1; return; }
        int dev = 0, cus = 0, per_cu = 0;
        if (hipGetDevice(&dev) != hipSuccess || hipDeviceGetAttribute(&cus, hipDeviceAttributeMultiprocessorCount, dev) != hipSuccess) { grid = -1; return; }
        if (hipFuncSetAttribute((const void*)fwd_kernel, hipFuncAttributeMaxDynamicSharedMemorySize, LDS_BYTES) != hipSuccess) { fprintf(stderr, "kernel_launch: hipFuncSetAttribute failed\n"); grid = -1; return; }
        if (hipOccupancyMaxActiveBlocksPerMultiprocessor(&per_cu, (const void*)fwd_kernel, NWAVES * 64, LDS_BYTES) != hipSuccess || per_cu < 1)
            fprintf(stderr, "kernel_launch: note: occupancy query reports %d workgroups per CU\n", per_cu);
        (void)hipGetLastError();
        grid = cus < 256 ? cus : 256;
    }
    if (grid < 0) return;
    if (hipMemsetAsync((char*)d_ws + WS_CTL, 0, CTL_ZERO_BYTES, stream) != hipSuccess) return;
    Args a{};
    for (int i = 0; i < 18; ++i) a.in[i] = (const float*)d_in[i];
    a.out = (float*)d_out; a.ws = (unsigned char*)d_ws;
#if N_LAUNCH_MODE == 1
    a.ph_lo = 0; a.ph_hi = PH_END;
    hipLaunchKernelGGL(fwd_kernel, dim3(grid), dim3(NWAVES * 64), LDS_BYTES, stream, a);
#else
    for (int s = 0; s < NSTEP; ++s)
        for (int p = 0; p < PH_PER_STEP; ++p) { if ((s & 1) && p >= 3) continue; a.ph_lo = s * PH_PER_STEP + p; a.ph_hi = a.ph_lo + 1;
            hipLaunchKernelGGL(fwd_kernel, dim3(grid), dim3(NWAVES * 64), LDS_BYTES, stream, a); }
    a.ph_lo = PH_FINAL; a.ph_hi = PH_END;
    hipLaunchKernelGGL(fwd_kernel, dim3(grid), dim3(NWAVES * 64), LDS_BYTES, stream, a);
#endif
    const hipError_t le = hipPeekAtLastError();
    if (le != hipSuccess) fprintf(stderr, "kernel_launch: launch failed: %s\n", hipGetErrorName(le));
}
```

Measured before the change: 41.03 ms.

## Fuse RMSNorm and rope prep into GEMM epilogues with split-bf16 residual stream

Replaces the fp32 residual stream with a hi/lo bf16 pair and has residual GEMM epilogues emit per-tile row sum-of-squares partials into a buffer. The following GEMM epilogues (SwiGLU, proj/gate) apply the RMS scaling from those partials, so the standalone RMSNorm phases are no longer needed. The rotary and per-head q/k normalisation prep phase is folded into the proj epilogue. Together these remove several full-activation passes and grid-wide phase boundaries, at the cost of heavier epilogues, an extra LDS barrier, and possible accuracy change from the split-bf16 residual and from applying the norm gain after the GEMM.

New measurement: 40.35 ms. No clear change (-1.7%).

```diff
diff --git a/kernel.hip b/kernel.hip
--- a/kernel.hip
+++ b/kernel.hip
@@ -2,6 +2,7 @@
 #include <cstdio>
 #include <cstdint>
 #define PROBE_MODE 3
+#define FUSE_PREP 1
 #ifndef REP_MASK
 #define REP_MASK 0
 #endif
@@ -25,12 +26,14 @@
 constexpr int YCOL_A = 0, YCOL_B = 512, YCOL_C = 1280;
 constexpr float NORM_EPS = 1e-6f;
 
-__device__ __forceinline__ unsigned cvt_pk_bf16(float lo, float hi) { unsigned r; asm volatile("v_cvt_pk_bf16_f32 %0, %1, %2" : "=v"(r) : "v"(lo), "v"(hi)); return r; }
+typedef __bf16 bf16x2_t __attribute__((ext_vector_type(2)));
+__device__ __forceinline__ unsigned cvt_pk_bf16(float lo, float hi) { const f32x2 v = {lo, hi}; const bf16x2_t b = __builtin_convertvector(v, bf16x2_t); return __builtin_bit_cast(unsigned, b); }
 __device__ __forceinline__ float bf_lo(unsigned w) { return __uint_as_float(w << 16); }
 __device__ __forceinline__ float bf_hi(unsigned w) { return __uint_as_float(w & 0xffff0000u); }
 __device__ __forceinline__ unsigned f2bf(float f) { unsigned u = __float_as_uint(f); return (u + 0x7fffu + ((u >> 16) & 1u)) >> 16; }
 __device__ __forceinline__ unsigned pk2(float lo, float hi) { return f2bf(lo) | (f2bf(hi) << 16); }
 
+__device__ __forceinline__ float row_ssq(const float* ssp, int row) { const f32x4* p = (const f32x4*)(ssp + (size_t)row * 8); const f32x4 a = p[0], b = p[1]; return ((a[0] + a[1]) + (a[2] + a[3])) + ((b[0] + b[1]) + (b[2] + b[3])); }
 namespace pg8 {
 constexpr int BM = 256, BK = 64, HALF = 128, HTB = HALF * BK * 2, STAGE_BYTES = 8 * HTB, NXCD = 8;
 __host__ __device__ __forceinline__ int lds_byte(int r, int c) { const int st = (r >> 4) * 2 + (c >> 5), rr = r & 15, cc = c & 31, ob = rr * 64 + cc * 2; return st * 1024 + (ob ^ (((ob >> 9) & 1) << 5)); }
@@ -55,72 +58,152 @@
 
 typedef f32x4 Acc[2][2][4][2];
 
-struct EpiSwiglu { static constexpr bool PERM = true, CHAIN = false; bf16_t* O;
+struct EpiSwiglu { static constexpr bool PERM = true, CHAIN = false; bf16_t* O; const float* ss;
     __device__ __forceinline__ void operator()(Acc& acc, const Unit& u, int wr, int wc, int fr, int fq) const {
         const int row0 = u.pm * BM + wr * 64 + fr, col0 = u.pn * HALF + wc * 32 + 8 * fq;
+        float rs[2][4];
 #pragma unroll
         for (int ai = 0; ai < 2; ++ai)
 #pragma unroll
+            for (int m = 0; m < 4; ++m) rs[ai][m] = row_ssq(ss, row0 + ai * HALF + m * 16);
+#pragma unroll
+        for (int ai = 0; ai < 2; ++ai)
+#pragma unroll
             for (int m = 0; m < 4; ++m) { bf16_t* rowp = O + (size_t)(row0 + ai * HALF + m * 16) * DFF + col0; float v[8];
+                const float r = __builtin_amdgcn_rsqf(rs[ai][m] * (1.0f / DM) + NORM_EPS);
 #pragma unroll
                 for (int n = 0; n < 2; ++n)
 #pragma unroll
-                    for (int j = 0; j < 4; ++j) { const float g = acc[ai][0][m][n][j], up = acc[ai][1][m][n][j];
+                    for (int j = 0; j < 4; ++j) { const float g = acc[ai][0][m][n][j] * r, up = acc[ai][1][m][n][j] * r;
                         const float e = __builtin_amdgcn_exp2f(g * -1.4426950408889634f); v[4 * n + j] = g * up * __builtin_amdgcn_rcpf(1.0f + e); }
                 u32x4 w; w.x = cvt_pk_bf16(v[0], v[1]); w.y = cvt_pk_bf16(v[2], v[3]); w.z = cvt_pk_bf16(v[4], v[5]); w.w = cvt_pk_bf16(v[6], v[7]);
                 *(u32x4*)rowp = w; }
     }
 };
-__device__ __forceinline__ f32x4 dpp_xor1(f32x4 v) { f32x4 r;
-#pragma unroll
-    for (int j = 0; j < 4; ++j) r[j] = __int_as_float(__builtin_amdgcn_mov_dpp(__float_as_int(v[j]), 0xB1, 0xF, 0xF, true));
-    return r; }
-struct EpiResid { static constexpr bool PERM = false, CHAIN = false; const float* r0; const float* r1; int split; float* out; float alpha; int mode; float* scratch;
+struct EpiStream { static constexpr bool PERM = true, CHAIN = false; bf16_t* hi; bf16_t* lo; float* ssq; float alpha; LAS float* tab;
     __device__ __forceinline__ void operator()(Acc& acc, const Unit& u, int wr, int wc, int fr, int fq) const {
-        if (REP_MASK && mode == 1) return;
-        const int rowt = u.pm * BM; const float* rb = rowt < split ? r0 + (size_t)rowt * DM : r1 + (size_t)(rowt - split) * DM;
-        const int odd = fr & 1;
-        const int rloc = wr * 64 + (fr & ~1), col0 = u.pn * BM + wc * 32 + 4 * fq + 16 * odd; float* ob = out + (size_t)rowt * DM;
+        const unsigned loff = (unsigned)(fr * DM + 8 * fq);
+        const size_t ub = (size_t)(u.pm * BM + wr * 64) * DM + u.pn * BM + wc * 32;
 #pragma unroll
         for (int ai = 0; ai < 2; ++ai) {
-            f32x4 r[4][2][2];
-#pragma unroll
-            for (int m = 0; m < 4; ++m) { const size_t off = (size_t)(rloc + ai * HALF + m * 16) * DM + col0;
-#pragma unroll
-                for (int bj = 0; bj < 2; ++bj)
-#pragma unroll
-                    for (int x = 0; x < 2; ++x) r[m][bj][x] = *(const f32x4*)(rb + off + bj * HALF + (size_t)x * DM); }
-#pragma unroll
-            for (int m = 0; m < 4; ++m) { const size_t off = (size_t)(rloc + ai * HALF + m * 16) * DM + col0;
-#pragma unroll
-                for (int bj = 0; bj < 2; ++bj) { const f32x4 a0 = acc[ai][bj][m][0], a1 = acc[ai][bj][m][1];
-                    const f32x4 rcv = dpp_xor1(odd ? a0 : a1);
-                    const f32x4 vx = odd ? rcv : a0, vy = odd ? a1 : rcv;
-                    *(f32x4*)(ob + off + bj * HALF) = r[m][bj][0] + vx * alpha; *(f32x4*)(ob + off + bj * HALF + DM) = r[m][bj][1] + vy * alpha; } }
+            u32x4 H[4][2], L[4][2];
+#pragma unroll
+            for (int m = 0; m < 4; ++m)
+#pragma unroll
+                for (int bj = 0; bj < 2; ++bj) { const size_t uo = ub + (size_t)(ai * HALF + m * 16) * DM + bj * HALF;
+                    H[m][bj] = *(const u32x4*)(hi + uo + loff); L[m][bj] = *(const u32x4*)(lo + uo + loff); }
+#pragma unroll
+            for (int m = 0; m < 4; ++m) { float sq = 0.f;
+#pragma unroll
+                for (int bj = 0; bj < 2; ++bj) { const size_t uo = ub + (size_t)(ai * HALF + m * 16) * DM + bj * HALF; const u32x4 h = H[m][bj], l = L[m][bj]; float x[8];
+                    x[0] = bf_lo(h.x) + bf_lo(l.x); x[1] = bf_hi(h.x) + bf_hi(l.x); x[2] = bf_lo(h.y) + bf_lo(l.y); x[3] = bf_hi(h.y) + bf_hi(l.y);
+                    x[4] = bf_lo(h.z) + bf_lo(l.z); x[5] = bf_hi(h.z) + bf_hi(l.z); x[6] = bf_lo(h.w) + bf_lo(l.w); x[7] = bf_hi(h.w) + bf_hi(l.w);
+#pragma unroll
+                    for (int j = 0; j < 4; ++j) { x[j] = fmaf(acc[ai][bj][m][0][j], alpha, x[j]); x[4 + j] = fmaf(acc[ai][bj][m][1][j], alpha, x[4 + j]); }
+#pragma unroll
+                    for (int j = 0; j < 8; ++j) sq = fmaf(x[j], x[j], sq);
+                    u32x4 nh, nl; nh.x = cvt_pk_bf16(x[0], x[1]); nh.y = cvt_pk_bf16(x[2], x[3]); nh.z = cvt_pk_bf16(x[4], x[5]); nh.w = cvt_pk_bf16(x[6], x[7]);
+                    nl.x = cvt_pk_bf16(x[0] - bf_lo(nh.x), x[1] - bf_hi(nh.x)); nl.y = cvt_pk_bf16(x[2] - bf_lo(nh.y), x[3] - bf_hi(nh.y));
+                    nl.z = cvt_pk_bf16(x[4] - bf_lo(nh.z), x[5] - bf_hi(nh.z)); nl.w = cvt_pk_bf16(x[6] - bf_lo(nh.w), x[7] - bf_hi(nh.w));
+                    *(u32x4*)(hi + uo + loff) = nh; *(u32x4*)(lo + uo + loff) = nl; }
+                sq += __shfl_xor(sq, 16); sq += __shfl_xor(sq, 32);
+                if (fq == 0) tab[(wr * 64 + ai * HALF + m * 16 + fr) * 4 + wc] = sq; }
             asm volatile("" ::: "memory"); }
+        asm volatile("s_waitcnt lgkmcnt(0)" ::: "memory"); __builtin_amdgcn_s_barrier(); asm volatile("" ::: "memory");
+        const int t = (wr * 4 + wc) * 64 + fq * 16 + fr;
+        if (t < BM) { const f32x4 p = *(const LAS f32x4*)(tab + t * 4); ssq[(size_t)(u.pm * BM + t) * 8 + u.pn] = (p[0] + p[1]) + (p[2] + p[3]); }
     }
 };
-struct EpiProjGate { static constexpr bool PERM = true, CHAIN = false; bf16_t* proj; bf16_t* gates; const float* bias;
+struct EpiProjGate { static constexpr bool PERM = true, CHAIN = false; bf16_t* proj; bf16_t* gates; const float* bias; const float* ss; const f32x2* rope; const f32x2* ropex; const float* gq; const float* gk; LAS float* tab;
+    __device__ __forceinline__ void store8(bf16_t* p, const float (&v)[8]) const { u32x4 w; w.x = cvt_pk_bf16(v[0], v[1]); w.y = cvt_pk_bf16(v[2], v[3]); w.z = cvt_pk_bf16(v[4], v[5]); w.w = cvt_pk_bf16(v[6], v[7]); *(u32x4*)p = w; }
     __device__ __forceinline__ void operator()(Acc& acc, const Unit& u, int wr, int wc, int fr, int fq) const {
-        const int row0 = u.pm * BM + wr * 64 + fr; const bool isg = u.pn >= INW / BM;
-        const int col0 = (isg ? (u.pn - INW / BM) * BM : u.pn * BM) + wc * 32 + 8 * fq;
-        bf16_t* base = isg ? gates : proj; const int ldc = isg ? GATEW : INW;
-        f32x4 bv[2][2];
-#pragma unroll
-        for (int bj = 0; bj < 2; ++bj)
-#pragma unroll
-            for (int n = 0; n < 2; ++n) bv[bj][n] = isg ? *(const f32x4*)(bias + col0 + bj * HALF + 4 * n) : (f32x4){0.f, 0.f, 0.f, 0.f};
+        const int pn = u.pn, rl0 = wr * 64 + fr, row0 = u.pm * BM + rl0;
+        float rs[2][4];
 #pragma unroll
         for (int ai = 0; ai < 2; ++ai)
 #pragma unroll
-            for (int m = 0; m < 4; ++m) { bf16_t* rowp = base + (size_t)(row0 + ai * HALF + m * 16) * ldc + col0;
-#pragma unroll
-                for (int bj = 0; bj < 2; ++bj) { f32x4 v0 = acc[ai][bj][m][0] + bv[bj][0], v1 = acc[ai][bj][m][1] + bv[bj][1];
-                    if (isg) {
-#pragma unroll
-                        for (int j = 0; j < 4; ++j) { v0[j] = __builtin_amdgcn_rcpf(1.0f + __builtin_amdgcn_exp2f(v0[j] * -1.4426950408889634f)); v1[j] = __builtin_amdgcn_rcpf(1.0f + __builtin_amdgcn_exp2f(v1[j] * -1.4426950408889634f)); } }
-                    u32x4 w; w.x = cvt_pk_bf16(v0[0], v0[1]); w.y = cvt_pk_bf16(v0[2], v0[3]); w.z = cvt_pk_bf16(v1[0], v1[1]); w.w = cvt_pk_bf16(v1[2], v1[3]);
-                    *(u32x4*)(rowp + bj * HALF) = w; } }
+            for (int m = 0; m < 4; ++m) rs[ai][m] = row_ssq(ss, row0 + ai * HALF + m * 16);
+#pragma unroll
+        for (int ai = 0; ai < 2; ++ai)
+#pragma unroll
+            for (int m = 0; m < 4; ++m) { const float r = __builtin_amdgcn_rsqf(rs[ai][m] * (1.0f / DM) + NORM_EPS);
+#pragma unroll
+                for (int bj = 0; bj < 2; ++bj) { acc[ai][bj][m][0] *= r; acc[ai][bj][m][1] *= r; } }
+        if (pn >= INW / BM) {
+            const int col0 = (pn - INW / BM) * BM + wc * 32 + 8 * fq;
+            f32x4 bv[2][2];
+#pragma unroll
+            for (int bj = 0; bj < 2; ++bj)
+#pragma unroll
+                for (int n = 0; n < 2; ++n) bv[bj][n] = *(const f32x4*)(bias + col0 + bj * HALF + 4 * n);
+#pragma unroll
+            for (int ai = 0; ai < 2; ++ai)
+#pragma unroll
+                for (int m = 0; m < 4; ++m) { bf16_t* rowp = gates + (size_t)(row0 + ai * HALF + m * 16) * GATEW + col0;
+#pragma unroll
+                    for (int bj = 0; bj < 2; ++bj) { float v[8];
+#pragma unroll
+                        for (int j = 0; j < 4; ++j) { v[j] = __builtin_amdgcn_rcpf(1.0f + __builtin_amdgcn_exp2f((acc[ai][bj][m][0][j] + bv[bj][0][j]) * -1.4426950408889634f));
+                                                      v[4 + j] = __builtin_amdgcn_rcpf(1.0f + __builtin_amdgcn_exp2f((acc[ai][bj][m][1][j] + bv[bj][1][j]) * -1.4426950408889634f)); }
+                        store8(rowp + bj * HALF, v); } }
+            return;
+        }
+        const int col0 = pn * BM + wc * 32 + 8 * fq;
+        const bool plain = !FUSE_PREP || (pn == 3) || (pn >= 10 && pn <= 12) || (pn == 17), axial = FUSE_PREP && (pn >= 13 && pn <= 16);
+        if (plain) {
+#pragma unroll
+            for (int ai = 0; ai < 2; ++ai)
+#pragma unroll
+                for (int m = 0; m < 4; ++m) { bf16_t* rowp = proj + (size_t)(row0 + ai * HALF + m * 16) * INW + col0;
+#pragma unroll
+                    for (int bj = 0; bj < 2; ++bj) { float v[8];
+#pragma unroll
+                        for (int j = 0; j < 4; ++j) { v[j] = acc[ai][bj][m][0][j]; v[4 + j] = acc[ai][bj][m][1][j]; }
+                        store8(rowp + bj * HALF, v); } }
+        } else if (!axial) {
+#pragma unroll
+            for (int ai = 0; ai < 2; ++ai)
+#pragma unroll
+                for (int m = 0; m < 4; ++m) { const int row = row0 + ai * HALF + m * 16, pos = row < S_P ? row : (row & (S_S - 1));
+                    const f32x4* cp = (const f32x4*)(rope + (size_t)pos * 64 + 16 * wc + 4 * fq); const f32x4 c01 = cp[0], c23 = cp[1];
+                    const float cs[4] = {c01[0], c01[2], c23[0], c23[2]}, sn[4] = {c01[1], c01[3], c23[1], c23[3]};
+                    bf16_t* rowp = proj + (size_t)row * INW + col0;
+#pragma unroll
+                    for (int bj = 0; bj < 2; ++bj) { float v[8];
+#pragma unroll
+                        for (int k = 0; k < 4; ++k) { const float x1 = acc[ai][bj][m][k >> 1][(2 * k) & 3], x2 = acc[ai][bj][m][k >> 1][((2 * k) & 3) + 1];
+                            v[2 * k] = x1 * cs[k] - x2 * sn[k]; v[2 * k + 1] = x2 * cs[k] + x1 * sn[k]; }
+                        store8(rowp + bj * HALF, v); } }
+        } else {
+            const float* g = (pn == 16 ? gk : gq) + 64 * (wc >> 1) + 16 * (wc & 1) + 4 * fq;
+            const f32x4 gA = *(const f32x4*)g, gB = *(const f32x4*)(g + 32);
+#pragma unroll
+            for (int ai = 0; ai < 2; ++ai)
+#pragma unroll
+                for (int m = 0; m < 4; ++m)
+#pragma unroll
+                    for (int bj = 0; bj < 2; ++bj) { float sq = 0.f;
+#pragma unroll
+                        for (int j = 0; j < 4; ++j) { sq = fmaf(acc[ai][bj][m][0][j], acc[ai][bj][m][0][j], sq); sq = fmaf(acc[ai][bj][m][1][j], acc[ai][bj][m][1][j], sq); }
+                        sq += __shfl_xor(sq, 16); sq += __shfl_xor(sq, 32);
+                        if (fq == 0) tab[((rl0 + ai * HALF + m * 16) * 2 + bj) * 4 + wc] = sq; }
+            asm volatile("s_waitcnt lgkmcnt(0)" ::: "memory"); __builtin_amdgcn_s_barrier(); asm volatile("" ::: "memory");
+#pragma unroll
+            for (int ai = 0; ai < 2; ++ai)
+#pragma unroll
+                for (int m = 0; m < 4; ++m) { const int rl = rl0 + ai * HALF + m * 16, row = u.pm * BM + rl, pos = row < S_P ? row : (row & (S_S - 1));
+                    const int id = (wc >> 1) ? (pos & 63) : (pos >> 6);
+                    const f32x4* cp = (const f32x4*)(ropex + (size_t)id * 32 + 16 * (wc & 1) + 4 * fq); const f32x4 c01 = cp[0], c23 = cp[1];
+                    const float cs[4] = {c01[0], c01[2], c23[0], c23[2]}, sn[4] = {c01[1], c01[3], c23[1], c23[3]};
+                    bf16_t* rowp = proj + (size_t)row * INW + col0;
+#pragma unroll
+                    for (int bj = 0; bj < 2; ++bj) { const f32x4 t = *(const LAS f32x4*)(tab + (rl * 2 + bj) * 4);
+                        const float rh = __builtin_amdgcn_rsqf(((t[0] + t[1]) + (t[2] + t[3])) * (1.0f / 128.0f) + NORM_EPS); float v[8];
+#pragma unroll
+                        for (int k = 0; k < 4; ++k) { const float x1 = acc[ai][bj][m][k >> 1][(2 * k) & 3] * rh * gA[k], x2 = acc[ai][bj][m][k >> 1][((2 * k) & 3) + 1] * rh * gB[k];
+                            v[2 * k] = x1 * cs[k] - x2 * sn[k]; v[2 * k + 1] = x2 * cs[k] + x1 * sn[k]; }
+                        store8(rowp + bj * HALF, v); } }
+        }
     }
 };
 struct EpiBranch { static constexpr bool PERM = true, CHAIN = true; const bf16_t* gates; bf16_t* O;
@@ -254,7 +337,7 @@
 #define KSWZ(row, colB) ((row) * 256 + ((colB) ^ (((row) & 7) << 4)))
 #define SBAR() __builtin_amdgcn_sched_barrier(0)
 __device__ __forceinline__ int crow(int r, int hi) { return (r & 3) + 8 * (r >> 2) + 4 * hi; }
-__device__ __forceinline__ unsigned cvtpk(float lo, float hi) { unsigned r; asm volatile("v_cvt_pk_bf16_f32 %0, %1, %2" : "=v"(r) : "v"(lo), "v"(hi)); return r; }
+__device__ __forceinline__ unsigned cvtpk(float lo, float hi) { return cvt_pk_bf16(lo, hi); }
 
 __device__ __forceinline__ void partialSM(f32x16& p0, f32x16& p1, float& m_reg, float& mn, float& alpha) {
   constexpr float C = SCALE * 1.4426950408889634f;
@@ -411,23 +494,28 @@
 }
 
 constexpr size_t MiB = 1u << 20;
-constexpr size_t WS_CTL = 0, CTL_ZERO_BYTES = 1 * MiB;
+constexpr size_t WS_CTL = 0;
+constexpr int NSS = 3 * DEPTH + 1;
+constexpr size_t CTL_ZERO_BYTES = 1 * MiB;
 constexpr size_t WS_ROPE = 1 * MiB;
 constexpr size_t WS_ROPEX = 9 * MiB;
 constexpr size_t WS_LSE = 10 * MiB;
-constexpr size_t WS_W = 12 * MiB;
+constexpr size_t WS_SS = 12 * MiB;
+constexpr size_t WS_W = 32 * MiB;
+static_assert(WS_SS + (size_t)NSS * M * 8 * 4 <= WS_W, "ssq buffers");
 constexpr size_t WO_F1IN = 0, WO_F1OUT = WO_F1IN + (size_t)NFF2 * DM * 2, WO_PG = WO_F1OUT + (size_t)DM * DFF * 2, WO_BR = WO_PG + (size_t)PGW * DM * 2,
                  WO_WO = WO_BR + (size_t)DM * DM * 2, WO_F2IN = WO_WO + (size_t)DM * DM * 2, WO_F2OUT = WO_F2IN + (size_t)NFF2 * DM * 2, W_BYTES = WO_F2OUT + (size_t)DM * DFF * 2;
-constexpr size_t WS_U = WS_W + ((W_BYTES + MiB - 1) / MiB) * MiB;
-constexpr size_t WS_Y = WS_U + (size_t)M * DM * 2;
+constexpr size_t WS_HI = WS_W + ((W_BYTES + MiB - 1) / MiB) * MiB;
+constexpr size_t WS_LO = WS_HI + (size_t)M * DM * 2;
+constexpr size_t WS_Y = WS_LO + (size_t)M * DM * 2;
 constexpr size_t WS_BIG = WS_Y + (size_t)M * DM * 2;
-constexpr size_t WS_PROJ = WS_BIG, WS_GATES = WS_BIG + (size_t)M * INW * 2;
+constexpr size_t WS_PROJ = WS_BIG, WS_GATES = WS_BIG + (size_t)M * INW * 2, WS_MERGED = WS_PROJ;
 constexpr size_t WS_END = WS_GATES + (size_t)M * GATEW * 2;
 static_assert((size_t)M * DFF * 2 <= WS_END - WS_BIG, "act fits the overlay");
 constexpr int CW_BAR = 4096;
 
 constexpr int RING_OFF = 0, RING_BYTES = 131072;
-constexpr int LDSCTL_OFF = RING_BYTES, MISC_OFF = LDSCTL_OFF + 320;
+constexpr int LDSCTL_OFF = RING_BYTES, MISC_OFF = LDSCTL_OFF + 320, HTAB_OFF = LDSCTL_OFF + 1024;
 constexpr int LDS_BYTES = 147456;
 constexpr int NWAVES = 8;
 
@@ -501,15 +589,23 @@
     for (int o = 1; o < 64; o <<= 1) v += __shfl_xor(v, o);
     return v;
 }
-__device__ __forceinline__ void transpose_item(const float* W, int K, int N, bf16_t* WT, int k0, int n0, int drow, LAS float* scr, int lane) {
+__device__ __forceinline__ int w_in_row(int n) {
+    const int d = n & 127, hb = n & ~127;
+    const bool plain = (n >= COL_VA && n < COL_QB) || (n >= COL_VB && n < COL_QC) || (n >= COL_VC), axial = (n >= COL_QC && n < COL_VC);
+    const int cs = 2 * (d & 63) + (d >> 6), ca = 2 * ((d & 31) + 32 * (d >> 6)) + ((d >> 5) & 1);
+    return FUSE_PREP ? hb + (plain ? d : (axial ? ca : cs)) : n;
+}
+template <bool MAPIN>
+__device__ __forceinline__ void transpose_item(const float* W, int K, int N, bf16_t* WT, int k0, int n0, int drow, const float* gain, LAS float* scr, int lane) {
 #pragma unroll 8
-    for (int i = 0; i < 32; ++i) { const int kk = 2 * i + (lane >> 5); scr[kk * 33 + (lane & 31)] = W[(size_t)(k0 + kk) * N + n0 + (lane & 31)]; }
+    for (int i = 0; i < 32; ++i) { const int kk = 2 * i + (lane >> 5); float w = W[(size_t)(k0 + kk) * N + n0 + (lane & 31)]; if (gain) w *= gain[k0 + kk]; scr[kk * 33 + (lane & 31)] = w; }
     LDS_WAIT(); asm volatile("" ::: "memory");
     const int c = lane & 7;
 #pragma unroll
     for (int j = 0; j < 4; ++j) { const int n = (lane >> 3) + 8 * j; const LAS float* s = scr + (8 * c) * 33 + n;
         u32x4 o; o.x = pk2(s[0 * 33], s[1 * 33]); o.y = pk2(s[2 * 33], s[3 * 33]); o.z = pk2(s[4 * 33], s[5 * 33]); o.w = pk2(s[6 * 33], s[7 * 33]);
-        *(GAS u32x4*)(WT + (size_t)(drow + n) * K + k0 + 8 * c) = o; }
+        const int dr = MAPIN ? w_in_row(n0 + n) : drow + n;
+        *(GAS u32x4*)(WT + (size_t)dr * K + k0 + 8 * c) = o; }
     LDS_WAIT(); asm volatile("" ::: "memory");
 }
 __device__ __forceinline__ void sincos_d(double a, float& s, float& c) {
@@ -552,13 +648,12 @@
     const float* xp = args.in[0]; const float* xs = args.in[1];
     float* out = args.out;
     f32x2* rope = (f32x2*)(ws + WS_ROPE); f32x2* ropex = (f32x2*)(ws + WS_ROPEX);
-    float* lseb = (float*)(ws + WS_LSE);
-    bf16_t* U = (bf16_t*)(ws + WS_U); bf16_t* Y = (bf16_t*)(ws + WS_Y);
+    float* lseb = (float*)(ws + WS_LSE); float* ssb = (float*)(ws + WS_SS);
+    bf16_t* HI = (bf16_t*)(ws + WS_HI); bf16_t* LO = (bf16_t*)(ws + WS_LO); bf16_t* Y = (bf16_t*)(ws + WS_Y); bf16_t* MERGED = (bf16_t*)(ws + WS_MERGED);
     bf16_t* ACT = (bf16_t*)(ws + WS_BIG); bf16_t* PROJ = (bf16_t*)(ws + WS_PROJ); bf16_t* GATES = (bf16_t*)(ws + WS_GATES);
     bf16_t* Wb = (bf16_t*)(ws + WS_W);
     const int NGW = G * NWAVES;
 #define LOCAL_IDS int tid = threadIdx.x; asm volatile("" : "+v"(tid)); const int lane = tid & 63, wave = __builtin_amdgcn_readfirstlane(tid >> 6), gw = vcu * NWAVES + wave; (void)lane; (void)gw;
-
     if (lo == 0) {
         int tid = threadIdx.x; asm volatile("" : "+v"(tid));
         const int gt = vcu * NWAVES * 64 + tid, NGT = G * NWAVES * 64;
@@ -570,11 +665,13 @@
             (ax ? ropex : rope)[ee] = (f32x2){cs, sn};
         }
     }
+
     for (int s = 0; s < NSTEP; ++s) {
         const int l = s >> 1, which = s & 1, pb = s * PH_PER_STEP;
+        if (which == 0) {
         PHASE_BEGIN(pb + 0)
             LOCAL_IDS
-            if (which == 0) {
+            {
                 LAS float* scr = (LAS float*)(ldsl + RING_OFF + wave * 16384);
                 constexpr int I_FIN = (DM / 64) * (NFF2 / 32), I_FOUT = (DFF / 64) * (DM / 32), I_IN = (DM / 64) * (INW / 32), I_GT = (DM / 64) * (GATEW / 32), I_SQ = (DM / 64) * (DM / 32);
                 constexpr int NITEMS = 2 * I_FIN + 2 * I_FOUT + I_IN + I_GT + 2 * I_SQ;
@@ -582,75 +679,58 @@
                 const float* w_in = args.in[6] + (size_t)l * DM * INW; const float* w_br = args.in[10] + (size_t)l * DM * DM;
                 const float* w_gt = args.in[11] + (size_t)l * DM * GATEW; const float* w_o = args.in[13] + (size_t)l * DM * DM;
                 const float* w_f2in = args.in[15] + (size_t)l * DM * NFF2; const float* w_f2out = args.in[16] + (size_t)l * DFF * DM;
+                const float* g1 = args.in[2] + (size_t)l * DM; const float* gm = args.in[5] + (size_t)l * DM; const float* g2 = args.in[14] + (size_t)l * DM;
                 for (int it = gw; it < NITEMS; it += NGW) {
                     int r = it;
                     if (r < 2 * I_FIN) { const bool sec = r >= I_FIN; if (sec) r -= I_FIN; const int nblk = NFF2 / 32, kb = r / nblk, nb = r % nblk, n0 = nb * 32;
                         const int half = n0 >= DFF ? 1 : 0, rem = n0 - half * DFF, drow = (rem >> 7) * 256 + half * 128 + (rem & 127);
-                        transpose_item(sec ? w_f2in : w_f1in, DM, NFF2, (bf16_t*)((char*)Wb + (sec ? WO_F2IN : WO_F1IN)), kb * 64, n0, drow, scr, lane); continue; }
+                        transpose_item<false>(sec ? w_f2in : w_f1in, DM, NFF2, (bf16_t*)((char*)Wb + (sec ? WO_F2IN : WO_F1IN)), kb * 64, n0, drow, sec ? g2 : g1, scr, lane); continue; }
                     r -= 2 * I_FIN;
                     if (r < 2 * I_FOUT) { const bool sec = r >= I_FOUT; if (sec) r -= I_FOUT; const int nblk = DM / 32, kb = r / nblk, nb = r % nblk;
-                        transpose_item(sec ? w_f2out : w_f1out, DFF, DM, (bf16_t*)((char*)Wb + (sec ? WO_F2OUT : WO_F1OUT)), kb * 64, nb * 32, nb * 32, scr, lane); continue; }
+                        transpose_item<false>(sec ? w_f2out : w_f1out, DFF, DM, (bf16_t*)((char*)Wb + (sec ? WO_F2OUT : WO_F1OUT)), kb * 64, nb * 32, nb * 32, nullptr, scr, lane); continue; }
                     r -= 2 * I_FOUT;
                     if (r < I_IN) { const int nblk = INW / 32, kb = r / nblk, nb = r % nblk;
-                        transpose_item(w_in, DM, INW, (bf16_t*)((char*)Wb + WO_PG), kb * 64, nb * 32, nb * 32, scr, lane); continue; }
+                        transpose_item<true>(w_in, DM, INW, (bf16_t*)((char*)Wb + WO_PG), kb * 64, nb * 32, 0, gm, scr, lane); continue; }
                     r -= I_IN;
                     if (r < I_GT) { const int nblk = GATEW / 32, kb = r / nblk, nb = r % nblk;
-                        transpose_item(w_gt, DM, GATEW, (bf16_t*)((char*)Wb + WO_PG), kb * 64, nb * 32, INW + nb * 32, scr, lane); continue; }
+                        transpose_item<false>(w_gt, DM, GATEW, (bf16_t*)((char*)Wb + WO_PG), kb * 64, nb * 32, INW + nb * 32, gm, scr, lane); continue; }
                     r -= I_GT;
                     { const bool sec = r >= I_SQ; if (sec) r -= I_SQ; const int nblk = DM / 32, kb = r / nblk, nb = r % nblk;
-                        transpose_item(sec ? w_o : w_br, DM, DM, (bf16_t*)((char*)Wb + (sec ? WO_WO : WO_BR)), kb * 64, nb * 32, nb * 32, scr, lane); }
+                        transpose_item<false>(sec ? w_o : w_br, DM, DM, (bf16_t*)((char*)Wb + (sec ? WO_WO : WO_BR)), kb * 64, nb * 32, nb * 32, nullptr, scr, lane); }
                 }
             }
-            {
-                const float* g = (which == 0 ? args.in[2] : args.in[14]) + (size_t)l * DM;
-                f32x4 gv[8];
-#pragma unroll
-                for (int j = 0; j < 8; ++j) gv[j] = ((const f32x4*)g)[lane + 64 * j];
+            if (s == 0) {
                 for (int m = gw; m < M; m += NGW) {
-                    const float* xrow = (s == 0) ? (m < S_P ? xp + (size_t)m * DM : xs + (size_t)(m - S_P) * DM) : out + (size_t)m * DM;
-                    const GAS f32x4* xr = (const GAS f32x4*)xrow + lane; f32x4 v[8]; float ss = 0.f;
-#pragma unroll
-                    for (int j = 0; j < 8; ++j) { v[j] = xr[64 * j]; ss += (v[j].x * v[j].x + v[j].y * v[j].y) + (v[j].z * v[j].z + v[j].w * v[j].w); }
-                    const float rstd = 1.0f / sqrtf(wave_sum(ss) * (1.0f / DM) + NORM_EPS);
-                    GAS u32x2* o8 = (GAS u32x2*)(U + (size_t)m * DM) + lane;
-#pragma unroll
-                    for (int j = 0; j < 8; ++j) { const f32x4 y = v[j] * rstd * gv[j]; o8[64 * j] = (u32x2){cvt_pk_bf16(y.x, y.y), cvt_pk_bf16(y.z, y.w)}; }
+                    const float* xrow = m < S_P ? xp + (size_t)m * DM : xs + (size_t)(m - S_P) * DM;
+                    const GAS f32x4* xr = (const GAS f32x4*)xrow + lane; f32x4 v[8]; float sq = 0.f;
+#pragma unroll
+                    for (int j = 0; j < 8; ++j) { v[j] = xr[64 * j]; sq += (v[j].x * v[j].x + v[j].y * v[j].y) + (v[j].z * v[j].z + v[j].w * v[j].w); }
+                    sq = wave_sum(sq); if (lane == 0) { *(f32x4*)(ssb + (size_t)m * 8) = (f32x4){sq, 0.f, 0.f, 0.f}; *(f32x4*)(ssb + (size_t)m * 8 + 4) = (f32x4){0.f, 0.f, 0.f, 0.f}; }
+                    GAS u32x2* oh = (GAS u32x2*)(HI + (size_t)m * DM) + lane; GAS u32x2* ol = (GAS u32x2*)(LO + (size_t)m * DM) + lane;
+#pragma unroll
+                    for (int j = 0; j < 8; ++j) { const u32x2 h = (u32x2){cvt_pk_bf16(v[j].x, v[j].y), cvt_pk_bf16(v[j].z, v[j].w)};
+                        oh[64 * j] = h; ol[64 * j] = (u32x2){cvt_pk_bf16(v[j].x - bf_lo(h.x), v[j].y - bf_hi(h.x)), cvt_pk_bf16(v[j].z - bf_lo(h.y), v[j].w - bf_hi(h.y))}; }
                 }
             }
         PHASE_END
+        }
         PHASE_BEGIN(pb + 1)
             pg8::PlainSched S; S.so.init(M, NFF2, G, bx, 8); S.nt = DM / 64;
-            pg8::EpiSwiglu E{ACT};
-            pg8::gemm_phase<pg8::EpiSwiglu, pg8::PlainSched>(ldsl + RING_OFF, U, (const bf16_t*)((char*)Wb + (which ? WO_F2IN : WO_F1IN)), DM, S, E);
+            pg8::EpiSwiglu E{ACT, ssb + (size_t)(3 * l + 2 * which) * M * 8};
+            pg8::gemm_phase<pg8::EpiSwiglu, pg8::PlainSched>(ldsl + RING_OFF, HI, (const bf16_t*)((char*)Wb + (which ? WO_F2IN : WO_F1IN)), DM, S, E);
         PHASE_END
         PHASE_BEGIN(pb + 2)
             pg8::PlainSched S; S.so.init(M, DM, G, bx, 4); S.nt = DFF / 64;
-            pg8::EpiResid E{s == 0 ? xp : out, s == 0 ? xs : out + (size_t)S_P * DM, S_P, out, rep_ == ((REP_MASK >> 2) & 1) ? 0.5f : 0.f, rep_ == ((REP_MASK >> 2) & 1) ? 0 : PROBE_MODE, (float*)(ws + WS_BIG)};
-            pg8::gemm_phase<pg8::EpiResid, pg8::PlainSched>(ldsl + RING_OFF, ACT, (const bf16_t*)((char*)Wb + (which ? WO_F2OUT : WO_F1OUT)), DFF, S, E);
+            pg8::EpiStream E{HI, LO, ssb + (size_t)(3 * l + 1 + 2 * which) * M * 8, rep_ == ((REP_MASK >> 2) & 1) ? 0.5f : 0.f, (LAS float*)(ldsl + HTAB_OFF)};
+            pg8::gemm_phase<pg8::EpiStream, pg8::PlainSched>(ldsl + RING_OFF, ACT, (const bf16_t*)((char*)Wb + (which ? WO_F2OUT : WO_F1OUT)), DFF, S, E);
         PHASE_END
         if (which == 0) {
-        PHASE_BEGIN(pb + 3)
-            LOCAL_IDS
-            const float* g = args.in[5] + (size_t)l * DM;
-            f32x4 gv[8];
-#pragma unroll
-            for (int j = 0; j < 8; ++j) gv[j] = ((const f32x4*)g)[lane + 64 * j];
-            for (int m = gw; m < M; m += NGW) {
-                const GAS f32x4* xr = (const GAS f32x4*)(out + (size_t)m * DM) + lane; f32x4 v[8]; float ss = 0.f;
-#pragma unroll
-                for (int j = 0; j < 8; ++j) { v[j] = xr[64 * j]; ss += (v[j].x * v[j].x + v[j].y * v[j].y) + (v[j].z * v[j].z + v[j].w * v[j].w); }
-                const float rstd = 1.0f / sqrtf(wave_sum(ss) * (1.0f / DM) + NORM_EPS);
-                GAS u32x2* o8 = (GAS u32x2*)(U + (size_t)m * DM) + lane;
-#pragma unroll
-                for (int j = 0; j < 8; ++j) { const f32x4 y = v[j] * rstd * gv[j]; o8[64 * j] = (u32x2){cvt_pk_bf16(y.x, y.y), cvt_pk_bf16(y.z, y.w)}; }
-            }
-        PHASE_END
         PHASE_BEGIN(pb + 4)
             pg8::PlainSched S; S.so.init(M, PGW, G, bx, 8); S.nt = DM / 64;
-            pg8::EpiProjGate E{PROJ, GATES, args.in[12] + (size_t)l * GATEW};
-            pg8::gemm_phase<pg8::EpiProjGate, pg8::PlainSched>(ldsl + RING_OFF, U, (const bf16_t*)((char*)Wb + WO_PG), DM, S, E);
+            pg8::EpiProjGate E{PROJ, GATES, args.in[12] + (size_t)l * GATEW, ssb + (size_t)(3 * l + 1) * M * 8, rope, ropex, args.in[8] + (size_t)l * 128, args.in[9] + (size_t)l * 128, (LAS float*)(ldsl + HTAB_OFF)};
+            pg8::gemm_phase<pg8::EpiProjGate, pg8::PlainSched>(ldsl + RING_OFF, HI, (const bf16_t*)((char*)Wb + WO_PG), DM, S, E);
         PHASE_END
-        PHASE_BEGIN(pb + 5)
+        if (!FUSE_PREP) { PHASE_BEGIN(pb + 5)
             LOCAL_IDS
             const float* gq = args.in[8] + (size_t)l * 128; const float* gk = args.in[9] + (size_t)l * 128;
             const int e1x = (lane >> 5) * 64 + (lane & 31), e2x = e1x + 32;
@@ -677,7 +757,7 @@
                     hp[e1x] = (bf16_t)f2bf(REP_MASK ? pk * x1 + pz * (y1 * cx.x - y2 * cx.y) : y1 * cx.x - y2 * cx.y); hp[e2x] = (bf16_t)f2bf(REP_MASK ? pk * x2 + pz * (y2 * cx.x + y1 * cx.y) : y2 * cx.x + y1 * cx.y);
                 }
             }
-        PHASE_END
+        PHASE_END }
         PHASE_BEGIN(pb + 6)
             char* alds = (char*)lds + RING_OFF;
             att::Band nob{0, 0, 0, 0, -1e30f, 0.f, nullptr, 0};
@@ -722,29 +802,30 @@
         PHASE_END
         PHASE_BEGIN(pb + 8)
             pg8::ChainSched S; S.so.init(M, DM, G, bx, 4);
-            pg8::EpiBranch E{GATES, U};
+            pg8::EpiBranch E{GATES, MERGED};
             pg8::gemm_phase<pg8::EpiBranch, pg8::ChainSched>(ldsl + RING_OFF, Y, (const bf16_t*)((char*)Wb + WO_BR), DM, S, E);
         PHASE_END
         PHASE_BEGIN(pb + 9)
             pg8::PlainSched S; S.so.init(M, DM, G, bx, 4); S.nt = DM / 64;
-            pg8::EpiResid E{out, out + (size_t)S_P * DM, S_P, out, rep_ == ((REP_MASK >> 9) & 1) ? 1.0f : 0.f, rep_ == ((REP_MASK >> 9) & 1) ? 0 : PROBE_MODE, (float*)(ws + WS_BIG)};
-            pg8::gemm_phase<pg8::EpiResid, pg8::PlainSched>(ldsl + RING_OFF, U, (const bf16_t*)((char*)Wb + WO_WO), DM, S, E);
+            pg8::EpiStream E{HI, LO, ssb + (size_t)(3 * l + 2) * M * 8, rep_ == ((REP_MASK >> 9) & 1) ? 1.0f : 0.f, (LAS float*)(ldsl + HTAB_OFF)};
+            pg8::gemm_phase<pg8::EpiStream, pg8::PlainSched>(ldsl + RING_OFF, MERGED, (const bf16_t*)((char*)Wb + WO_WO), DM, S, E);
         PHASE_END
         }
     }
     PHASE_BEGIN(PH_FINAL)
         LOCAL_IDS
-        const float* g = args.in[17];
+        const float* g = args.in[17]; const float* ssf = ssb + (size_t)(NSS - 1) * M * 8;
         f32x4 gv[8];
 #pragma unroll
         for (int j = 0; j < 8; ++j) gv[j] = ((const f32x4*)g)[lane + 64 * j];
         for (int m = gw; m < M; m += NGW) {
-            GAS f32x4* xr = (GAS f32x4*)(out + (size_t)m * DM) + lane; f32x4 v[8]; float ss = 0.f;
-#pragma unroll
-            for (int j = 0; j < 8; ++j) { v[j] = xr[64 * j]; ss += (v[j].x * v[j].x + v[j].y * v[j].y) + (v[j].z * v[j].z + v[j].w * v[j].w); }
-            const float rstd = 1.0f / sqrtf(wave_sum(ss) * (1.0f / DM) + NORM_EPS);
-#pragma unroll
-            for (int j = 0; j < 8; ++j) xr[64 * j] = v[j] * rstd * gv[j];
+            const float rstd = 1.0f / sqrtf(row_ssq(ssf, m) * (1.0f / DM) + NORM_EPS);
+            const GAS u32x2* ph = (const GAS u32x2*)(HI + (size_t)m * DM) + lane; const GAS u32x2* pl = (const GAS u32x2*)(LO + (size_t)m * DM) + lane;
+            GAS f32x4* xr = (GAS f32x4*)(out + (size_t)m * DM) + lane;
+#pragma unroll
+            for (int j = 0; j < 8; ++j) { const u32x2 h = ph[64 * j], w = pl[64 * j];
+                const f32x4 x = (f32x4){bf_lo(h.x) + bf_lo(w.x), bf_hi(h.x) + bf_hi(w.x), bf_lo(h.y) + bf_lo(w.y), bf_hi(h.y) + bf_hi(w.y)};
+                xr[64 * j] = x * rstd * gv[j]; }
         }
     PHASE_END
 #undef PHASE_BEGIN
@@ -774,9 +855,13 @@
 #if N_LAUNCH_MODE == 1
     a.ph_lo = 0; a.ph_hi = PH_END;
     hipLaunchKernelGGL(fwd_kernel, dim3(grid), dim3(NWAVES * 64), LDS_BYTES, stream, a);
+#ifdef RUN_TWICE
+    (void)hipMemsetAsync((char*)d_ws + WS_CTL, 0, CTL_ZERO_BYTES, stream);
+    hipLaunchKernelGGL(fwd_kernel, dim3(grid), dim3(NWAVES * 64), LDS_BYTES, stream, a);
+#endif
 #else
     for (int s = 0; s < NSTEP; ++s)
-        for (int p = 0; p < PH_PER_STEP; ++p) { if ((s & 1) && p >= 3) continue; a.ph_lo = s * PH_PER_STEP + p; a.ph_hi = a.ph_lo + 1;
+        for (int p = 0; p < PH_PER_STEP; ++p) { if (p == 3 || p == 5 || ((s & 1) && (p == 0 || p >= 3))) continue; a.ph_lo = s * PH_PER_STEP + p; a.ph_hi = a.ph_lo + 1;
             hipLaunchKernelGGL(fwd_kernel, dim3(grid), dim3(NWAVES * 64), LDS_BYTES, stream, a); }
     a.ph_lo = PH_FINAL; a.ph_hi = PH_END;
     hipLaunchKernelGGL(fwd_kernel, dim3(grid), dim3(NWAVES * 64), LDS_BYTES, stream, a);
```
